# Performance work log

Hardware: AMD Instinct MI355X
Metric: run time of the kernel (lower is better)

Reference implementation:

```python
"""Two-layer hybrid diffusion / flow-matching backbone over latent tokens with a context prefix.

Inputs:
  x      (BATCH, SEQ, D_MODEL)      noisy latent tokens, flattened grid (row = t // GRID_W, col = t % GRID_W)
  c      (BATCH, D_MODEL)           per-sample conditioning (timestep + pooled condition)
  ctx    (BATCH, CTX_LEN, D_MODEL)  context tokens (un-noised prefix, no positions)
  c_ctx  (D_MODEL,)                 learned modulation vector used for context tokens
  remaining arrays: per-layer weights stacked along a leading DEPTH axis, plus final_g.
Output:
  (BATCH, SEQ, D_MODEL) latent stream after the final RMSNorm.

Per layer (same weights for context and latent tokens):
  adaLN (shift, scale, gate) x 2 <- SiLU(cond) @ w_mod + b_mod   (cond = c for latent, c_ctx for context)
  sub-layer 1: RMSNorm -> modulate -> one combined input projection whose columns feed
     [S5 channels | MLA kv latent | MLA rotary key | MLA q latent | Hyena v,x1,x2 | 3 branch gates]
     branch A: bidirectional order-2 Hyena (width-3 short conv, implicit long filters applied via FFT)
     branch B: bidirectional grouped S5 (complex diagonal ZOH, associative scan, D skip, GLU);
               each latent scan starts from the final context state of the same direction
     branch C: multi-head latent attention; latent queries attend in one softmax to latent + context keys;
               decoupled rotary key with 2-D axial positions on latent tokens only
     each branch -> D_MODEL, per-channel sigmoid gates, sum, output projection, gated residual
  sub-layer 2: RMSNorm -> modulate -> SwiGLU with width-3 depthwise conv over positions -> gated residual
Context tokens read only context tokens in every mixer.
"""
import math
import jax
import jax.numpy as jnp
from jax import lax

D_MODEL = 1024
BATCH = 8
SEQ = 8192
DEPTH = 2

GRID_W = 64
CTX_LEN = 256
EPS = 1e-6

HY_WIDTH = 384
HY_ORDER = 2
HY_BANDS = 8
HY_FEAT = 1 + 2 * HY_BANDS
HY_FILTER_HIDDEN = 64
HY_FILTER_OUT = 2 * HY_ORDER * HY_WIDTH
HY_MIN_DECAY = -math.log(1e-2) / 1.5
HY_MAX_DECAY = -math.log(1e-2) / 0.3

S5_WIDTH = 384
S5_GROUP = 16
S5_GROUPS = S5_WIDTH // S5_GROUP
S5_STATE = 64
S5_MIN_STEP = 1e-3
S5_MAX_STEP = 1e-1

MLA_HEADS = 8
MLA_NOPE = 64
MLA_ROPE = 32
MLA_V = 64
MLA_Q_LORA = 512
MLA_KV_LORA = 256
MLA_WIDTH = MLA_HEADS * MLA_V
MLA_SCALE = (MLA_NOPE + MLA_ROPE) ** -0.5
ROPE_THETA = 10000.0
Q_BLOCK = 128

FFN_HIDDEN = 2816

N_BRANCH = 3
COL_S5 = 0
COL_KV = COL_S5 + S5_WIDTH
COL_KR = COL_KV + MLA_KV_LORA
COL_Q = COL_KR + MLA_ROPE
COL_HY = COL_Q + MLA_Q_LORA
COL_GATE = COL_HY + (HY_ORDER + 1) * HY_WIDTH
IN_WIDTH = COL_GATE + N_BRANCH * D_MODEL
CTX_SIDE_COLS = COL_Q


def rmsnorm(x, g):
    xf = x.astype(jnp.float32)
    y = xf * lax.rsqrt(jnp.mean(xf * xf, axis=-1, keepdims=True) + EPS)
    return (y * g.astype(jnp.float32)).astype(x.dtype)


def dwconv3(x, w, b):
    xp = jnp.pad(x, ((0, 0), (1, 1), (0, 0)))
    return xp[:, :-2] * w[0] + xp[:, 1:-1] * w[1] + xp[:, 2:] * w[2] + b


def hyena_filters(L, f_w1, f_b1, f_w2, f_b2, f_w3, f_freq, f_decay):
    t = jnp.arange(L, dtype=jnp.float32)[:, None]
    t_norm = t / L
    bands = jnp.arange(1, HY_BANDS + 1, dtype=jnp.float32)
    ang = (2.0 * math.pi / L) * t * bands
    feats = jnp.concatenate([t_norm, jnp.cos(ang), jnp.sin(ang)], axis=-1)
    freq = f_freq.astype(jnp.float32)
    z = jnp.sin(freq * (feats @ f_w1.astype(jnp.float32) + f_b1.astype(jnp.float32)))
    z = jnp.sin(freq * (z @ f_w2.astype(jnp.float32) + f_b2.astype(jnp.float32)))
    h = (z @ f_w3.astype(jnp.float32)) * jnp.exp(-t_norm * jnp.abs(f_decay.astype(jnp.float32)))
    h = h.reshape(L, 2, HY_ORDER, HY_WIDTH)
    h = h / jnp.sum(jnp.abs(h), axis=(0, 1), keepdims=True)
    return h[:, 0], h[:, 1]


def bidir_long_conv(u, hf, hb, bias):
    L = u.shape[1]
    C = u.shape[2]
    taps = jnp.concatenate([hf, jnp.zeros((1, C), hf.dtype), hb[:0:-1]], axis=0)
    u_f = jnp.fft.rfft(u.astype(jnp.float32), n=2 * L, axis=1)
    t_f = jnp.fft.rfft(taps, n=2 * L, axis=0)
    y = jnp.fft.irfft(u_f * t_f[None], n=2 * L, axis=1)[:, :L]
    return (y + u.astype(jnp.float32) * bias.astype(jnp.float32)).astype(u.dtype)


def hyena(p, conv_w, conv_b, hf, hb, bias):
    z = dwconv3(p, conv_w, conv_b)
    parts = jnp.split(z, HY_ORDER + 1, axis=-1)
    u = parts[0]
    for o in range(HY_ORDER):
        u = parts[o + 1] * bidir_long_conv(u, hf[:, o], hb[:, o], bias[o])
    return u


def s5_discretize(lam_re, lam_im, log_step, b_re, b_im):
    lam = lax.complex(lam_re.astype(jnp.float32), lam_im.astype(jnp.float32))
    step = jnp.exp(log_step.astype(jnp.float32))[:, None]
    a_bar = jnp.exp(lam * step)
    b_bar = ((a_bar - 1.0) / lam)[..., None] * lax.complex(b_re.astype(jnp.float32), b_im.astype(jnp.float32))
    return a_bar, b_bar


def _linear_recurrence_combine(left, right):
    a_l, b_l = left
    a_r, b_r = right
    return a_r * a_l, a_r * b_l + b_r


def s5_states(u, a_bar, b_bar, h0):
    L = u.shape[1]
    bu = jnp.einsum('blgc,gnc->blgn', u.astype(jnp.complex64), b_bar)
    if h0 is not None:
        bu = bu.at[:, 0].add(a_bar * h0)
    a = jnp.broadcast_to(a_bar, (1, L) + a_bar.shape)
    _, h = lax.associative_scan(_linear_recurrence_combine, (a, bu), axis=1)
    return h


def s5_readout(h, c_mat):
    return jnp.real(jnp.einsum('blgn,gcn->blgc', h, c_mat))


def s5_glu(y, w_glu):
    y = jax.nn.gelu(y)
    a, g = jnp.split(y @ w_glu.astype(jnp.float32), 2, axis=-1)
    return a * jax.nn.sigmoid(g)


def _flip(s, flip):
    return s[:, ::-1] if flip else s


def s5_branch(u, uc, lam_re, lam_im, log_step, b_re, b_im, c_re, c_im, d_skip, w_glu, with_ctx_out):
    B, L, _ = u.shape
    Lc = uc.shape[1]
    uf = u.astype(jnp.float32)
    ucf = uc.astype(jnp.float32)
    ug = uf.reshape(B, L, S5_GROUPS, S5_GROUP)
    ucg = ucf.reshape(B, Lc, S5_GROUPS, S5_GROUP)
    d32 = d_skip.astype(jnp.float32)
    y = d32 * uf
    yc = d32 * ucf if with_ctx_out else None
    for d in range(2):
        a_bar, b_bar = s5_discretize(lam_re[d], lam_im[d], log_step[d], b_re[d], b_im[d])
        c_mat = lax.complex(c_re[d].astype(jnp.float32), c_im[d].astype(jnp.float32))
        flip = d == 1
        hc = s5_states(_flip(ucg, flip), a_bar, b_bar, None)
        h = s5_states(_flip(ug, flip), a_bar, b_bar, hc[:, -1])
        y = y + _flip(s5_readout(h, c_mat), flip).reshape(B, L, S5_WIDTH)
        if with_ctx_out:
            yc = yc + _flip(s5_readout(hc, c_mat), flip).reshape(B, Lc, S5_WIDTH)
    out = s5_glu(y, w_glu).astype(u.dtype)
    out_c = s5_glu(yc, w_glu).astype(uc.dtype) if with_ctx_out else None
    return out, out_c


def axial_rope_tables(L):
    rows = L // GRID_W
    row = jnp.repeat(jnp.arange(rows, dtype=jnp.float32), GRID_W)
    col = jnp.tile(jnp.arange(GRID_W, dtype=jnp.float32), rows)
    n_ax = MLA_ROPE // 4
    inv = ROPE_THETA ** (-jnp.arange(n_ax, dtype=jnp.float32) / n_ax)
    ang = jnp.concatenate([row[:, None] * inv, col[:, None] * inv], axis=-1)
    return jnp.cos(ang), jnp.sin(ang)


def apply_rope(x, cos, sin):
    half = x.shape[-1] // 2
    x1 = x[..., :half].astype(jnp.float32)
    x2 = x[..., half:].astype(jnp.float32)
    c = cos[None, :, None, :]
    s = sin[None, :, None, :]
    return jnp.concatenate([x1 * c - x2 * s, x1 * s + x2 * c], axis=-1).astype(x.dtype)


def mla_keys_values(p_kv, p_kr, g_kv, w_ukv, rope):
    B, L, _ = p_kv.shape
    kv = (rmsnorm(p_kv, g_kv) @ w_ukv).reshape(B, L, MLA_HEADS, MLA_NOPE + MLA_V)
    k_nope, v = kv[..., :MLA_NOPE], kv[..., MLA_NOPE:]
    k_rope = p_kr[:, :, None, :]
    if rope is not None:
        k_rope = apply_rope(k_rope, rope[0], rope[1])
    k = jnp.concatenate([k_nope, jnp.broadcast_to(k_rope, (B, L, MLA_HEADS, MLA_ROPE))], axis=-1)
    return k, v


def mla_queries(p_q, g_q, w_uq, rope):
    B, L, _ = p_q.shape
    q = (rmsnorm(p_q, g_q) @ w_uq).reshape(B, L, MLA_HEADS, MLA_NOPE + MLA_ROPE)
    q_nope, q_rope = q[..., :MLA_NOPE], q[..., MLA_NOPE:]
    if rope is not None:
        q_rope = apply_rope(q_rope, rope[0], rope[1])
    return jnp.concatenate([q_nope, q_rope], axis=-1) * MLA_SCALE


def attention(q, k, v):
    s = jnp.einsum('bqhd,bkhd->bhqk', q, k, preferred_element_type=jnp.float32)
    p = jax.nn.softmax(s, axis=-1)
    return jnp.einsum('bhqk,bkhd->bqhd', p.astype(v.dtype), v)


def blocked_attention(q, k, v):
    B, L, H, Dk = q.shape
    nb = L // Q_BLOCK
    qb = q.reshape(B, nb, Q_BLOCK, H, Dk).transpose(1, 0, 2, 3, 4)
    ob = lax.map(lambda q_blk: attention(q_blk, k, v), qb)
    return ob.transpose(1, 0, 2, 3, 4).reshape(B, L, H, ob.shape[-1])


def merge_branches(p_gate, y_hy, y_s5, y_mla, w_br_hy, w_br_s5, w_br_mla, w_o):
    g_hy, g_s5, g_mla = jnp.split(jax.nn.sigmoid(p_gate), N_BRANCH, axis=-1)
    merged = g_hy * (y_hy @ w_br_hy) + g_s5 * (y_s5 @ w_br_s5) + g_mla * (y_mla @ w_br_mla)
    return merged @ w_o


def conv_ffn(h, w_up, conv_w, conv_b, w_down):
    a = dwconv3(h @ w_up, conv_w, conv_b)
    u, g = jnp.split(a, 2, axis=-1)
    return (jax.nn.silu(u) * g) @ w_down


def setup_inputs(seed: int = 0) -> dict:
    key = jax.random.key(seed)
    ks = iter(jax.random.split(key, 64))

    def nrm(shape, scale):
        return jax.random.normal(next(ks), shape, jnp.float32) * scale

    def gain(shape):
        return 1.0 + nrm(shape, 0.01)

    D = D_MODEL
    G, N, CG = S5_GROUPS, S5_STATE, S5_GROUP
    HID = HY_FILTER_HIDDEN
    n_idx = jnp.arange(N, dtype=jnp.float32)
    return {
        "x": nrm((BATCH, SEQ, D), 1.0),
        "c": nrm((BATCH, D), 1.0),
        "ctx": nrm((BATCH, CTX_LEN, D), 1.0),
        "c_ctx": nrm((D,), 1.0),
        "w_mod": nrm((DEPTH, D, 6 * D), 0.5 * D ** -0.5),
        "b_mod": nrm((DEPTH, 6 * D), 0.01),
        "norm1_g": gain((DEPTH, D)),
        "norm2_g": gain((DEPTH, D)),
        "w_in": nrm((DEPTH, D, IN_WIDTH), D ** -0.5),
        "hy_conv_w": nrm((DEPTH, 3, (HY_ORDER + 1) * HY_WIDTH), 3 ** -0.5),
        "hy_conv_b": nrm((DEPTH, (HY_ORDER + 1) * HY_WIDTH), 0.01),
        "hy_f_w1": nrm((DEPTH, HY_FEAT, HID), HY_FEAT ** -0.5),
        "hy_f_b1": nrm((DEPTH, HID), 0.1),
        "hy_f_w2": nrm((DEPTH, HID, HID), HID ** -0.5),
        "hy_f_b2": nrm((DEPTH, HID), 0.1),
        "hy_f_w3": nrm((DEPTH, HID, HY_FILTER_OUT), HID ** -0.5),
        "hy_f_freq": 1.0 + nrm((DEPTH, HID), 0.1),
        "hy_f_decay": jax.random.uniform(next(ks), (DEPTH, HY_FILTER_OUT), jnp.float32, HY_MIN_DECAY, HY_MAX_DECAY),
        "hy_bias": nrm((DEPTH, HY_ORDER, HY_WIDTH), 1.0),
        "s5_lam_re": -0.5 + nrm((DEPTH, 2, G, N), 0.01),
        "s5_lam_im": math.pi * n_idx + nrm((DEPTH, 2, G, N), 0.01),
        "s5_log_step": jax.random.uniform(next(ks), (DEPTH, 2, G), jnp.float32, math.log(S5_MIN_STEP), math.log(S5_MAX_STEP)),
        "s5_b_re": nrm((DEPTH, 2, G, N, CG), (2 * CG) ** -0.5),
        "s5_b_im": nrm((DEPTH, 2, G, N, CG), (2 * CG) ** -0.5),
        "s5_c_re": nrm((DEPTH, 2, G, CG, N), N ** -0.5),
        "s5_c_im": nrm((DEPTH, 2, G, CG, N), N ** -0.5),
        "s5_d": nrm((DEPTH, S5_WIDTH), 1.0),
        "s5_w_glu": nrm((DEPTH, S5_WIDTH, 2 * S5_WIDTH), S5_WIDTH ** -0.5),
        "mla_g_q": gain((DEPTH, MLA_Q_LORA)),
        "mla_w_uq": nrm((DEPTH, MLA_Q_LORA, MLA_HEADS * (MLA_NOPE + MLA_ROPE)), MLA_Q_LORA ** -0.5),
        "mla_g_kv": gain((DEPTH, MLA_KV_LORA)),
        "mla_w_ukv": nrm((DEPTH, MLA_KV_LORA, MLA_HEADS * (MLA_NOPE + MLA_V)), MLA_KV_LORA ** -0.5),
        "w_br_hy": nrm((DEPTH, HY_WIDTH, D), HY_WIDTH ** -0.5),
        "w_br_s5": nrm((DEPTH, S5_WIDTH, D), S5_WIDTH ** -0.5),
        "w_br_mla": nrm((DEPTH, MLA_WIDTH, D), MLA_WIDTH ** -0.5),
        "w_o": nrm((DEPTH, D, D), D ** -0.5),
        "ffn_w_up": nrm((DEPTH, D, 2 * FFN_HIDDEN), D ** -0.5),
        "ffn_conv_w": nrm((DEPTH, 3, 2 * FFN_HIDDEN), 3 ** -0.5),
        "ffn_conv_b": nrm((DEPTH, 2 * FFN_HIDDEN), 0.01),
        "ffn_w_down": nrm((DEPTH, FFN_HIDDEN, D), FFN_HIDDEN ** -0.5),
        "final_g": gain((D,)),
    }


def reference(x, c, ctx, c_ctx, w_mod, b_mod, norm1_g, norm2_g, w_in, hy_conv_w, hy_conv_b,
              hy_f_w1, hy_f_b1, hy_f_w2, hy_f_b2, hy_f_w3, hy_f_freq, hy_f_decay, hy_bias,
              s5_lam_re, s5_lam_im, s5_log_step, s5_b_re, s5_b_im, s5_c_re, s5_c_im, s5_d, s5_w_glu,
              mla_g_q, mla_w_uq, mla_g_kv, mla_w_ukv, w_br_hy, w_br_s5, w_br_mla, w_o,
              ffn_w_up, ffn_conv_w, ffn_conv_b, ffn_w_down, final_g):
    B, L, _ = x.shape
    Lc = ctx.shape[1]
    rope = axial_rope_tables(L)
    xc = ctx
    for i in range(DEPTH):
        ctx_out = i < DEPTH - 1
        mod = (jax.nn.silu(c) @ w_mod[i] + b_mod[i])[:, None, :]
        mod_c = jax.nn.silu(c_ctx) @ w_mod[i] + b_mod[i]
        sh1, sc1, g1, sh2, sc2, g2 = jnp.split(mod, 6, axis=-1)
        sh1c, sc1c, g1c, sh2c, sc2c, g2c = jnp.split(mod_c, 6, axis=-1)

        h = rmsnorm(x, norm1_g[i]) * (1.0 + sc1) + sh1
        hc = rmsnorm(xc, norm1_g[i]) * (1.0 + sc1c) + sh1c
        p = h @ w_in[i]
        pc = hc @ (w_in[i] if ctx_out else w_in[i][:, :CTX_SIDE_COLS])

        y_s5, yc_s5 = s5_branch(p[..., COL_S5:COL_KV], pc[..., COL_S5:COL_KV],
                                s5_lam_re[i], s5_lam_im[i], s5_log_step[i], s5_b_re[i], s5_b_im[i],
                                s5_c_re[i], s5_c_im[i], s5_d[i], s5_w_glu[i], ctx_out)

        k_lat, v_lat = mla_keys_values(p[..., COL_KV:COL_KR], p[..., COL_KR:COL_Q], mla_g_kv[i], mla_w_ukv[i], rope)
        k_ctx, v_ctx = mla_keys_values(pc[..., COL_KV:COL_KR], pc[..., COL_KR:COL_Q], mla_g_kv[i], mla_w_ukv[i], None)
        q_lat = mla_queries(p[..., COL_Q:COL_HY], mla_g_q[i], mla_w_uq[i], rope)
        y_mla = blocked_attention(q_lat, jnp.concatenate([k_lat, k_ctx], axis=1),
                                  jnp.concatenate([v_lat, v_ctx], axis=1)).reshape(B, L, MLA_WIDTH)

        filt = (hy_f_w1[i], hy_f_b1[i], hy_f_w2[i], hy_f_b2[i], hy_f_w3[i], hy_f_freq[i], hy_f_decay[i])
        hf, hb = hyena_filters(L, *filt)
        y_hy = hyena(p[..., COL_HY:COL_GATE], hy_conv_w[i], hy_conv_b[i], hf, hb, hy_bias[i])

        x = x + g1 * merge_branches(p[..., COL_GATE:], y_hy, y_s5, y_mla,
                                    w_br_hy[i], w_br_s5[i], w_br_mla[i], w_o[i])

        if ctx_out:
            hfc, hbc = hyena_filters(Lc, *filt)
            yc_hy = hyena(pc[..., COL_HY:COL_GATE], hy_conv_w[i], hy_conv_b[i], hfc, hbc, hy_bias[i])
            q_ctx = mla_queries(pc[..., COL_Q:COL_HY], mla_g_q[i], mla_w_uq[i], None)
            yc_mla = attention(q_ctx, k_ctx, v_ctx).reshape(B, Lc, MLA_WIDTH)
            xc = xc + g1c * merge_branches(pc[..., COL_GATE:], yc_hy, yc_s5, yc_mla,
                                           w_br_hy[i], w_br_s5[i], w_br_mla[i], w_o[i])

        x = x + g2 * conv_ffn(rmsnorm(x, norm2_g[i]) * (1.0 + sc2) + sh2,
                              ffn_w_up[i], ffn_conv_w[i], ffn_conv_b[i], ffn_w_down[i])
        if ctx_out:
            xc = xc + g2c * conv_ffn(rmsnorm(xc, norm2_g[i]) * (1.0 + sc2c) + sh2c,
                                     ffn_w_up[i], ffn_conv_w[i], ffn_conv_b[i], ffn_w_down[i])
    return rmsnorm(x, final_g)
```

## Files before the change

kernel.hip:

```cpp
#include <hip/hip_runtime.h>
#include <hip/hip_cooperative_groups.h>
#include <cstdio>
namespace cg = cooperative_groups;

typedef _Float16 h16;
typedef _Float16 h16x8 __attribute__((ext_vector_type(8)));
typedef _Float16 h16x4 __attribute__((ext_vector_type(4)));
typedef float f32x4 __attribute__((ext_vector_type(4)));
typedef float f32x16 __attribute__((ext_vector_type(16)));
#define DI __device__ __forceinline__

constexpr int DM = 1024, NBATCH = 8, SEQ = 8192, CTXL = 256, TLAT = 65536, TCTX = 2048, TT = 67584;
constexpr int KEYS = SEQ + CTXL;
constexpr int NTHREADS = 256;
constexpr float EPS = 1e-6f;
constexpr float QSCALE = 0.10206207261596575f * 1.4426950408889634f;

constexpr long WT_WIN = 0, WT_WGATE = WT_WIN + 2432L * 1024, WT_UKV = WT_WGATE + 3072L * 1024, WT_UQ = WT_UKV + 1024L * 256,
               WT_GLU = WT_UQ + 1024L * 512, WT_BRHY = WT_GLU + 768L * 384, WT_BRS5 = WT_BRHY + 1024L * 384,
               WT_BRMLA = WT_BRS5 + 1024L * 384, WT_WO = WT_BRMLA + 1024L * 512, WT_UP = WT_WO + 1024L * 1024,
               WT_DOWN = WT_UP + 5632L * 1024, WT_LAYER = WT_DOWN + 1024L * 2816;
constexpr size_t al256(size_t x) { return (x + 255) / 256 * 256; }
constexpr size_t OFF_WT = 0;
constexpr size_t OFF_H1 = al256(OFF_WT + 2 * WT_LAYER * 2);
constexpr size_t OFF_U = al256(OFF_H1 + (size_t)TT * 1024 * 2);
constexpr size_t OFF_KVLAT = al256(OFF_U + (size_t)TT * 384 * 2);
constexpr size_t OFF_QLAT = al256(OFF_KVLAT + (size_t)TT * 256 * 2);
constexpr size_t OFF_PHY = al256(OFF_QLAT + (size_t)TT * 512 * 2);
constexpr size_t OFF_PHYC = al256(OFF_PHY + (size_t)NBATCH * 1152 * SEQ * 2);
constexpr size_t OFF_Q = al256(OFF_PHYC + (size_t)NBATCH * 1152 * CTXL * 2);
constexpr size_t OFF_K = al256(OFF_Q + (size_t)64 * KEYS * 96 * 2);
constexpr size_t OFF_VT = al256(OFF_K + (size_t)64 * KEYS * 96 * 2);
constexpr size_t OFF_YS5PRE = al256(OFF_VT + (size_t)64 * 64 * KEYS * 2);
constexpr size_t OFF_YHY = al256(OFF_YS5PRE + (size_t)TT * 384 * 2);
constexpr size_t OFF_FILT = al256(OFF_YHY + (size_t)TT * 384 * 2);
constexpr size_t OFF_TAPSC = al256(OFF_FILT + (size_t)768 * 2 * SEQ * 8);
constexpr size_t OFF_E = al256(OFF_TAPSC + (size_t)768 * 2 * CTXL * 4);
constexpr size_t OFF_XC = al256(OFF_E + (size_t)NBATCH * 2 * 24 * 132 * 64 * 8);
constexpr size_t OFF_MOD = al256(OFF_XC + (size_t)TCTX * 1024 * 4);
constexpr size_t OFF_Z2 = al256(OFF_MOD + (size_t)2 * 9 * 6144 * 4);
constexpr size_t OFF_Z2C = al256(OFF_Z2 + (size_t)2 * SEQ * 64 * 4);
constexpr size_t OFF_S5A = al256(OFF_Z2C + (size_t)2 * CTXL * 64 * 4);
constexpr size_t OFF_S5A64 = al256(OFF_S5A + (size_t)2 * 2 * 24 * 64 * 8);
constexpr size_t OFF_S5B = al256(OFF_S5A64 + (size_t)2 * 2 * 24 * 64 * 8);
constexpr size_t OFF_S5C = al256(OFF_S5B + (size_t)2 * 2 * 24 * 64 * 16 * 8);
constexpr size_t OFF_ROPE = al256(OFF_S5C + (size_t)2 * 2 * 24 * 16 * 128 * 2);
constexpr size_t OFF_END = al256(OFF_ROPE + (size_t)SEQ * 16 * 8);
constexpr size_t OFF_YS5 = OFF_U, OFF_YMLA = OFF_QLAT, OFF_MERGED = OFF_Q, OFF_F = OFF_U, OFF_H2 = OFF_H1;
static_assert(OFF_END <= (size_t)1024 * 1024 * 1024, "workspace over 1 GiB");
static_assert(OFF_F + (size_t)TT * 2816 * 2 <= OFF_FILT, "f alias overruns");
static_assert(OFF_MERGED + (size_t)TT * 1024 * 2 <= OFF_VT, "merged alias overruns");

constexpr int SMEM_BYTES = 73728 + 2048;

struct Params {
  const float* in[41];
  float* out;
  char* ws;
  unsigned long long pad_;
};
enum { I_X = 0, I_C, I_CTX, I_CCTX, I_WMOD, I_BMOD, I_N1G, I_N2G, I_WIN, I_HCW, I_HCB, I_FW1, I_FB1, I_FW2, I_FB2, I_FW3, I_FFREQ,
       I_FDECAY, I_HBIAS, I_LAMRE, I_LAMIM, I_LOGSTEP, I_BRE, I_BIM, I_CRE, I_CIM, I_S5D, I_WGLU, I_GQ, I_WUQ, I_GKV, I_WUKV,
       I_WBRHY, I_WBRS5, I_WBRMLA, I_WO, I_WUP, I_FCW, I_FCB, I_WDOWN, I_FINALG };

DI int tidx() { int t = threadIdx.x; asm volatile("" : "+v"(t)); return t; }
DI int opaque_tid() { return tidx(); }
DI float sigmoidf_(float x) { return 1.f / (1.f + __expf(-x)); }
DI float siluf_(float x) { return x / (1.f + __expf(-x)); }
DI float geluf_(float x) { float z = 0.7978845608028654f * (x + 0.044715f * x * x * x); float t = 1.f - 2.f / (1.f + __expf(2.f * z)); return 0.5f * x * (1.f + t); }
DI float wave_sum(float v) { for (int o = 32; o > 0; o >>= 1) v += __shfl_xor(v, o); return v; }
DI float wave_max(float v) { for (int o = 32; o > 0; o >>= 1) v = fmaxf(v, __shfl_xor(v, o)); return v; }
DI void dsincos(double x, double& s, double& c) {
  const double TWO_PI = 6.283185307179586476925287;
  double r = x - TWO_PI * rint(x / TWO_PI);
  double r2 = r * r, ts = r, tc = 1.0; s = r; c = 1.0;
  for (int k = 1; k <= 15; ++k) { tc = -tc * r2 / (double)((2 * k - 1) * (2 * k)); c += tc; ts = -ts * r2 / (double)((2 * k) * (2 * k + 1)); s += ts; }
}
DI float2 twid(float f) { return make_float2(__builtin_amdgcn_cosf(f), __builtin_amdgcn_sinf(f)); }
DI float2 cmul(float2 a, float2 b) { return make_float2(a.x * b.x - a.y * b.y, a.x * b.y + a.y * b.x); }

struct Tok { int b, pos, ctx, mrow; };
DI Tok tokinfo(int t) { Tok k; if (t < TLAT) { k.b = t >> 13; k.pos = t & 8191; k.ctx = 0; k.mrow = k.b; } else { int u = t - TLAT; k.b = u >> 8; k.pos = u & 255; k.ctx = 1; k.mrow = 8; } return k; }

struct Stg { uint4 a0, a1, a2, a3, b0, b1, b2, b3; };
DI uint4 ld_or_zero(const h16* p, bool ok) { uint4 v = make_uint4(0, 0, 0, 0); if (ok) v = *reinterpret_cast<const uint4*>(p); return v; }
DI void g_load(Stg& s, const h16* __restrict__ Ap, const h16* __restrict__ Bp, long a32, long b32, int k0, int srow, int a_lo, int a_hi) {
  s.a0 = ld_or_zero(Ap + k0, srow >= a_lo && srow < a_hi);
  s.a1 = ld_or_zero(Ap + a32 + k0, srow + 32 >= a_lo && srow + 32 < a_hi);
  s.a2 = ld_or_zero(Ap + 2 * a32 + k0, srow + 64 >= a_lo && srow + 64 < a_hi);
  s.a3 = ld_or_zero(Ap + 3 * a32 + k0, srow + 96 >= a_lo && srow + 96 < a_hi);
  s.b0 = *reinterpret_cast<const uint4*>(Bp + k0); s.b1 = *reinterpret_cast<const uint4*>(Bp + b32 + k0);
  s.b2 = *reinterpret_cast<const uint4*>(Bp + 2 * b32 + k0); s.b3 = *reinterpret_cast<const uint4*>(Bp + 3 * b32 + k0);
}
DI void s_write(char* sw, const Stg& s) {
  *reinterpret_cast<uint4*>(sw) = s.a0; *reinterpret_cast<uint4*>(sw + 32 * 144) = s.a1; *reinterpret_cast<uint4*>(sw + 64 * 144) = s.a2; *reinterpret_cast<uint4*>(sw + 96 * 144) = s.a3;
  *reinterpret_cast<uint4*>(sw + 18432) = s.b0; *reinterpret_cast<uint4*>(sw + 18432 + 32 * 144) = s.b1; *reinterpret_cast<uint4*>(sw + 18432 + 64 * 144) = s.b2; *reinterpret_cast<uint4*>(sw + 18432 + 96 * 144) = s.b3;
}
DI void mma_step(f32x4 (&acc)[4][4], const char* sra, const char* srb) {
#pragma unroll
  for (int ks = 0; ks < 2; ++ks) {
    h16x8 af[4], bf[4];
#pragma unroll
    for (int m = 0; m < 4; ++m) af[m] = *reinterpret_cast<const h16x8*>(sra + m * 16 * 144 + ks * 64);
#pragma unroll
    for (int n = 0; n < 4; ++n) bf[n] = *reinterpret_cast<const h16x8*>(srb + n * 16 * 144 + ks * 64);
#pragma unroll
    for (int m = 0; m < 4; ++m)
#pragma unroll
      for (int n = 0; n < 4; ++n) acc[m][n] = __builtin_amdgcn_mfma_f32_16x16x32_f16(af[m], bf[n], acc[m][n], 0, 0, 0);
  }
}
DI void gemm_kloop(f32x4 (&acc)[4][4], const h16* __restrict__ A, long lda, int a_lo, int a_hi,
                   const h16* __restrict__ Bt, long ldb, int K, char* smem, int tid) {
  const int lane = tid & 63, wid = tid >> 6, wr = wid >> 1, wc = wid & 1, fr = lane & 15, fq = lane >> 4;
  Stg s0, s1;
  const int srow = tid >> 3, skc = tid & 7;
  const h16* Ap = A + (long)srow * lda + skc * 8; const h16* Bp = Bt + (long)srow * ldb + skc * 8;
  const long a32 = 32 * lda, b32 = 32 * ldb;
  char* sw = smem + srow * 144 + skc * 16;
  const char* sra = smem + (wr * 64 + fr) * 144 + fq * 16; const char* srb = smem + 18432 + (wc * 64 + fr) * 144 + fq * 16;
  const int nk = K >> 6;
  g_load(s0, Ap, Bp, a32, b32, 0, srow, a_lo, a_hi); g_load(s1, Ap, Bp, a32, b32, 64, srow, a_lo, a_hi);
  s_write(sw, s0); __syncthreads();
  for (int kt = 0; kt < nk; kt += 2) {
    if (kt + 2 < nk) g_load(s0, Ap, Bp, a32, b32, (kt + 2) << 6, srow, a_lo, a_hi);
    mma_step(acc, sra, srb);
    s_write(sw + 36864, s1);
    __syncthreads();
    if (kt + 3 < nk) g_load(s1, Ap, Bp, a32, b32, (kt + 3) << 6, srow, a_lo, a_hi);
    mma_step(acc, sra + 36864, srb + 36864);
    if (kt + 2 < nk) s_write(sw, s0);
    __syncthreads();
  }
}
struct TileWalk { int lb, nlb, m0, Mx, NT, nfull; };
DI TileWalk tw_init(int MT, int NT) { TileWalk w; w.lb = blockIdx.x >> 3; w.nlb = gridDim.x >> 3; w.Mx = MT >> 3; w.m0 = (blockIdx.x & 7) * w.Mx; w.NT = NT; w.nfull = (w.Mx >> 3) * 8 * NT; return w; }
DI int tw_count(const TileWalk& w) { return w.Mx * w.NT; }
DI void tw_decode(const TileWalk& w, int idx, int& mt, int& nt) {
  if (idx < w.nfull) { const int mg = idx / (8 * w.NT), r = idx % (8 * w.NT); nt = r >> 3; mt = w.m0 + mg * 8 + (r & 7); }
  else { const int rem = w.Mx & 7, r = idx - w.nfull; nt = r / rem; mt = w.m0 + (w.Mx & ~7) + r % rem; }
}
DI void acc_zero(f32x4 (&acc)[4][4]) {
#pragma unroll
  for (int m = 0; m < 4; ++m)
#pragma unroll
    for (int n = 0; n < 4; ++n) acc[m][n] = f32x4{0.f, 0.f, 0.f, 0.f};
}
DI void row_rms(const h16* __restrict__ A, long lda, int K, float* rs) {
  const int tid = tidx(), row = tid >> 1, half = tid & 1;
  const h16* p = A + (long)row * lda + half * (K >> 1);
  float ss = 0.f;
  for (int k = 0; k < (K >> 1); k += 8) {
    h16x8 v = *reinterpret_cast<const h16x8*>(p + k);
#pragma unroll
    for (int j = 0; j < 8; ++j) { float f = (float)v[j]; ss += f * f; }
  }
  ss += __shfl_xor(ss, 1);
  if (half == 0) rs[row] = rsqrtf(ss / (float)K + EPS);
}
DI int map_interleave(int n, int half) { int tile = n >> 7, r = n & 127, sub = r >> 4, fr = r & 15; int j = tile * 64 + (sub >> 1) * 16 + fr; return (sub & 1) ? half + j : j; }
DI int map_col(int mat, int n) {
  switch (mat) {
    case 0: if (n < 640) return n; if (n < 2304) return n + 32; if (n < 2336) return n - 2304 + 640; return -1;
    case 1: return 2336 + n;
    case 3: { int h = n >> 7, j = n & 127; return j < 96 ? h * 96 + j : -1; }
    case 4: return map_interleave(n, 384);
    case 9: return map_interleave(n, 2816);
    default: return n;
  }
}
struct MatDesc { const float* src; const float* scale; long dst; int K, Nmy, Nsrc; };
DI MatDesc get_mat(const Params& P, int layer, int mat) {
  MatDesc d; d.scale = nullptr;
  switch (mat) {
    case 0: d.src = P.in[I_WIN] + (long)layer * 1024 * 5408; d.dst = WT_WIN; d.K = 1024; d.Nmy = 2432; d.Nsrc = 5408; break;
    case 1: d.src = P.in[I_WIN] + (long)layer * 1024 * 5408; d.dst = WT_WGATE; d.K = 1024; d.Nmy = 3072; d.Nsrc = 5408; break;
    case 2: d.src = P.in[I_WUKV] + (long)layer * 256 * 1024; d.dst = WT_UKV; d.K = 256; d.Nmy = 1024; d.Nsrc = 1024; d.scale = P.in[I_GKV] + layer * 256; break;
    case 3: d.src = P.in[I_WUQ] + (long)layer * 512 * 768; d.dst = WT_UQ; d.K = 512; d.Nmy = 1024; d.Nsrc = 768; d.scale = P.in[I_GQ] + layer * 512; break;
    case 4: d.src = P.in[I_WGLU] + (long)layer * 384 * 768; d.dst = WT_GLU; d.K = 384; d.Nmy = 768; d.Nsrc = 768; break;
    case 5: d.src = P.in[I_WBRHY] + (long)layer * 384 * 1024; d.dst = WT_BRHY; d.K = 384; d.Nmy = 1024; d.Nsrc = 1024; break;
    case 6: d.src = P.in[I_WBRS5] + (long)layer * 384 * 1024; d.dst = WT_BRS5; d.K = 384; d.Nmy = 1024; d.Nsrc = 1024; break;
    case 7: d.src = P.in[I_WBRMLA] + (long)layer * 512 * 1024; d.dst = WT_BRMLA; d.K = 512; d.Nmy = 1024; d.Nsrc = 1024; break;
    case 8: d.src = P.in[I_WO] + (long)layer * 1024 * 1024; d.dst = WT_WO; d.K = 1024; d.Nmy = 1024; d.Nsrc = 1024; break;
    case 9: d.src = P.in[I_WUP] + (long)layer * 1024 * 5632; d.dst = WT_UP; d.K = 1024; d.Nmy = 5632; d.Nsrc = 5632; break;
    default: d.src = P.in[I_WDOWN] + (long)layer * 2816 * 1024; d.dst = WT_DOWN; d.K = 2816; d.Nmy = 1024; d.Nsrc = 1024; break;
  }
  return d;
}
constexpr int WT_TILES_PER_LAYER = 608 + 768 + 64 + 128 + 72 + 96 + 96 + 128 + 256 + 1408 + 704;
DI void item_wt(const Params& P, int item, char* smem) {
  const int layer = item / WT_TILES_PER_LAYER; int r = item % WT_TILES_PER_LAYER;
  const int cnt[11] = {608, 768, 64, 128, 72, 96, 96, 128, 256, 1408, 704};
  int mat = 0;
#pragma unroll
  for (int i = 0; i < 10; ++i) { if (mat == i && r >= cnt[i]) { r -= cnt[i]; mat = i + 1; } }
  MatDesc d = get_mat(P, layer, mat);
  const int kt = d.K >> 6, n0 = (r / kt) * 64, k0 = (r % kt) * 64;
  float* tile = reinterpret_cast<float*>(smem);
  h16* dst = reinterpret_cast<h16*>(P.ws + OFF_WT) + (long)layer * WT_LAYER + d.dst;
  const int tid = tidx(), lx = tid & 63, ly = tid >> 6;
  const int sc = map_col(mat, n0 + lx);
#pragma unroll 4
  for (int i = 0; i < 16; ++i) { int kk = i * 4 + ly; tile[kk * 65 + lx] = sc >= 0 ? d.src[(long)(k0 + kk) * d.Nsrc + sc] : 0.f; }
  __syncthreads();
  const float s = d.scale ? d.scale[k0 + lx] : 1.f;
#pragma unroll 4
  for (int i = 0; i < 16; ++i) { int nn = i * 4 + ly; dst[(long)(n0 + nn) * d.K + k0 + lx] = (h16)(tile[lx * 65 + nn] * s); }
  __syncthreads();
}
DI void item_mod(const Params& P, int item, char* smem) {
  const int layer = item / 96, n0 = (item % 96) * 64;
  float* s = reinterpret_cast<float*>(smem);
  float* part = s + 9 * 1024;
  const int tid = tidx(), lane = tid & 63, wid = tid >> 6;
  for (int i = tid; i < 9 * 1024; i += NTHREADS) { float v = i < 8192 ? P.in[I_C][i] : P.in[I_CCTX][i - 8192]; s[i] = siluf_(v); }
  __syncthreads();
  const float* w = P.in[I_WMOD] + (long)layer * 1024 * 6144 + n0 + lane;
  float acc[9];
#pragma unroll
  for (int r = 0; r < 9; ++r) acc[r] = 0.f;
  for (int k = wid * 256; k < wid * 256 + 256; ++k) {
    const float wv = w[(long)k * 6144];
#pragma unroll
    for (int r = 0; r < 9; ++r) acc[r] += s[r * 1024 + k] * wv;
  }
#pragma unroll
  for (int r = 0; r < 9; ++r) part[(wid * 9 + r) * 64 + lane] = acc[r];
  __syncthreads();
  float* mod = reinterpret_cast<float*>(P.ws + OFF_MOD) + (long)layer * 9 * 6144;
  for (int i = tid; i < 9 * 64; i += NTHREADS) {
    const int r = i >> 6, c = i & 63;
    mod[r * 6144 + n0 + c] = part[(0 * 9 + r) * 64 + c] + part[(1 * 9 + r) * 64 + c] + part[(2 * 9 + r) * 64 + c] + part[(3 * 9 + r) * 64 + c] + P.in[I_BMOD][layer * 6144 + n0 + c];
  }
  __syncthreads();
}
DI void item_hymlp(const Params& P, int item, char* smem) {
  const int layer = item / 132; int r = item % 132;
  const int isc = r >= 128; const int Lf = isc ? CTXL : SEQ; const int t0 = (isc ? r - 128 : r) * 64;
  float* z1 = reinterpret_cast<float*>(smem);
  const int tid = tidx(), tl = tid >> 2, h0 = (tid & 3) * 16; const int t = t0 + tl;
  const float* w1 = P.in[I_FW1] + layer * 17 * 64; const float* b1 = P.in[I_FB1] + layer * 64;
  const float* w2 = P.in[I_FW2] + layer * 64 * 64; const float* b2 = P.in[I_FB2] + layer * 64; const float* fq = P.in[I_FFREQ] + layer * 64;
  float feat[17]; feat[0] = (float)t / (float)Lf;
#pragma unroll
  for (int k = 1; k <= 8; ++k) { float rev = (float)((t * k) % Lf) / (float)Lf; feat[k] = __builtin_amdgcn_cosf(rev); feat[8 + k] = __builtin_amdgcn_sinf(rev); }
#pragma unroll 4
  for (int j = 0; j < 16; ++j) {
    const int h = h0 + j; float a = b1[h];
#pragma unroll
    for (int f = 0; f < 17; ++f) a += feat[f] * w1[f * 64 + h];
    z1[tl * 65 + h] = __sinf(fq[h] * a);
  }
  __syncthreads();
  float* z2 = isc ? reinterpret_cast<float*>(P.ws + OFF_Z2C) + (long)layer * CTXL * 64 : reinterpret_cast<float*>(P.ws + OFF_Z2) + (long)layer * SEQ * 64;
  float a2[16];
#pragma unroll
  for (int j = 0; j < 16; ++j) a2[j] = b2[h0 + j];
  for (int k = 0; k < 64; ++k) {
    const float zv = z1[tl * 65 + k];
#pragma unroll
    for (int j = 0; j < 16; ++j) a2[j] += zv * w2[k * 64 + h0 + j];
  }
#pragma unroll
  for (int j = 0; j < 16; ++j) z2[(long)t * 64 + h0 + j] = __sinf(fq[h0 + j] * a2[j]);
  __syncthreads();
}
DI void item_s5disc(const Params& P, int item) {
  const int layer = item / 12, dir = (item % 12) / 6, gb = item % 6;
  const int tid = tidx(), g = gb * 4 + (tid >> 6), n = tid & 63;
  const int ld = layer * 2 + dir; const long gi = (long)ld * 24 + g;
  const double lre = P.in[I_LAMRE][gi * 64 + n], lim = P.in[I_LAMIM][gi * 64 + n];
  const double step = exp((double)P.in[I_LOGSTEP][gi]);
  double sn, cs; dsincos(lim * step, sn, cs);
  const double mag = exp(lre * step);
  const double are = mag * cs, aim = mag * sn;
  const double nr = are - 1.0, ni = aim, den = lre * lre + lim * lim;
  const double fre = (nr * lre + ni * lim) / den, fim = (ni * lre - nr * lim) / den;
  float2* A = reinterpret_cast<float2*>(P.ws + OFF_S5A); float2* A64 = reinterpret_cast<float2*>(P.ws + OFF_S5A64);
  A[gi * 64 + n] = make_float2((float)are, (float)aim);
  double pr = are, pi = aim;
  for (int i = 0; i < 6; ++i) { double t = pr * pr - pi * pi; pi = 2.0 * pr * pi; pr = t; }
  A64[gi * 64 + n] = make_float2((float)pr, (float)pi);
  float2* Bb = reinterpret_cast<float2*>(P.ws + OFF_S5B) + (gi * 64 + n) * 16;
  const float* bre = P.in[I_BRE] + (gi * 64 + n) * 16; const float* bim = P.in[I_BIM] + (gi * 64 + n) * 16;
  for (int c = 0; c < 16; ++c) { double br = bre[c], bi = bim[c]; Bb[c] = make_float2((float)(fre * br - fim * bi), (float)(fre * bi + fim * br)); }
  h16* Ct = reinterpret_cast<h16*>(P.ws + OFF_S5C) + gi * 16 * 128;
  const float* cre = P.in[I_CRE] + gi * 16 * 64; const float* cim = P.in[I_CIM] + gi * 16 * 64;
  for (int c = 0; c < 16; ++c) { Ct[c * 128 + n] = (h16)cre[c * 64 + n]; Ct[c * 128 + 64 + n] = (h16)(-cim[c * 64 + n]); }
}
DI void item_rope(const Params& P, int item) {
  const int idx = item * NTHREADS + tidx(); const int pos = idx >> 4, i = idx & 15;
  const double inv[8] = {1.0, 0.31622776601683794, 0.1, 0.031622776601683794, 0.01, 0.0031622776601683794, 0.001, 0.00031622776601683794};
  double iv = 1.0;
#pragma unroll
  for (int k = 0; k < 8; ++k) if ((i & 7) == k) iv = inv[k];
  const double ang = (double)(i < 8 ? (pos >> 6) : (pos & 63)) * iv;
  double s, c; dsincos(ang, s, c);
  reinterpret_cast<float2*>(P.ws + OFF_ROPE)[idx] = make_float2((float)c, (float)s);
}
constexpr int PRO_N_WT = 2 * WT_TILES_PER_LAYER, PRO_N_MOD = 192, PRO_N_HY = 264, PRO_N_S5 = 24, PRO_N_ROPE = 512;
DI void phase_prologue(const Params& P, char* smem) {
  const int total = PRO_N_MOD + PRO_N_HY + PRO_N_S5 + PRO_N_ROPE + PRO_N_WT;
  for (int it = blockIdx.x; it < total; it += gridDim.x) {
    int i = it;
    if (i < PRO_N_MOD) { item_mod(P, i, smem); continue; } i -= PRO_N_MOD;
    if (i < PRO_N_HY) { item_hymlp(P, i, smem); continue; } i -= PRO_N_HY;
    if (i < PRO_N_S5) { item_s5disc(P, i); continue; } i -= PRO_N_S5;
    if (i < PRO_N_ROPE) { item_rope(P, i); continue; } i -= PRO_N_ROPE;
    item_wt(P, i, smem);
  }
}

DI const float* xrow_src(const Params& P, int layer_stage, int t) {
  if (t < TLAT) return (layer_stage == 0 ? P.in[I_X] : P.out) + (long)t * 1024;
  return (layer_stage == 0 ? P.in[I_CTX] : reinterpret_cast<const float*>(P.ws + OFF_XC)) + (long)(t - TLAT) * 1024;
}
DI float* xrow_dst(const Params& P, int t) {
  if (t < TLAT) return P.out + (long)t * 1024;
  return reinterpret_cast<float*>(P.ws + OFF_XC) + (long)(t - TLAT) * 1024;
}
DI void normmod_rows(const Params& P, int layer, int which, int stage, int ntok, int item, int nitems_stride) {
  const int tid = tidx(), lane = tid & 63, wid = tid >> 6;
  const float* g = P.in[which ? I_N2G : I_N1G] + layer * 1024;
  const float* mod = reinterpret_cast<const float*>(P.ws + OFF_MOD) + (long)layer * 9 * 6144;
  h16* H = reinterpret_cast<h16*>(P.ws + OFF_H1);
  for (int rg = item; rg * 4 < ntok; rg += nitems_stride) {
    const int t = rg * 4 + wid;
    const Tok k = tokinfo(t);
    const float* xr = xrow_src(P, stage, t);
    const float* sh = mod + k.mrow * 6144 + (which ? 3 : 0) * 1024; const float* sc = sh + 1024;
    float4 v[4]; float ss = 0.f;
#pragma unroll
    for (int i = 0; i < 4; ++i) { v[i] = *reinterpret_cast<const float4*>(xr + i * 256 + lane * 4); ss += v[i].x * v[i].x + v[i].y * v[i].y + v[i].z * v[i].z + v[i].w * v[i].w; }
    ss = wave_sum(ss);
    const float r = rsqrtf(ss * (1.f / 1024.f) + EPS);
#pragma unroll
    for (int i = 0; i < 4; ++i) {
      const int c = i * 256 + lane * 4;
      const float4 gg = *reinterpret_cast<const float4*>(g + c), s1 = *reinterpret_cast<const float4*>(sc + c), s0 = *reinterpret_cast<const float4*>(sh + c);
      h16x4 o;
      o[0] = (h16)(v[i].x * r * gg.x * (1.f + s1.x) + s0.x); o[1] = (h16)(v[i].y * r * gg.y * (1.f + s1.y) + s0.y);
      o[2] = (h16)(v[i].z * r * gg.z * (1.f + s1.z) + s0.z); o[3] = (h16)(v[i].w * r * gg.w * (1.f + s1.w) + s0.w);
      *reinterpret_cast<h16x4*>(H + (long)t * 1024 + c) = o;
    }
  }
}
DI void phase_final(const Params& P) {
  const int lane = tidx() & 63, wid = tidx() >> 6;
  const float* g = P.in[I_FINALG];
  for (int rg = blockIdx.x; rg * 4 < TLAT; rg += gridDim.x) {
    float* xr = P.out + (long)(rg * 4 + wid) * 1024;
    float4 v[4]; float ss = 0.f;
#pragma unroll
    for (int i = 0; i < 4; ++i) { v[i] = *reinterpret_cast<const float4*>(xr + i * 256 + lane * 4); ss += v[i].x * v[i].x + v[i].y * v[i].y + v[i].z * v[i].z + v[i].w * v[i].w; }
    ss = wave_sum(ss);
    const float r = rsqrtf(ss * (1.f / 1024.f) + EPS);
#pragma unroll
    for (int i = 0; i < 4; ++i) {
      const int c = i * 256 + lane * 4; const float4 gg = *reinterpret_cast<const float4*>(g + c);
      *reinterpret_cast<float4*>(xr + c) = make_float4(v[i].x * r * gg.x, v[i].y * r * gg.y, v[i].z * r * gg.z, v[i].w * r * gg.w);
    }
  }
}
template <int S> DI void fft_dif_pass(float2* X, int h) {
  const int hs = h >> (S - 1);
#pragma unroll 1
  for (int item = tidx(); item < (8192 >> S); item += NTHREADS) {
    const int j = item % hs, blk = item / hs, i0 = blk * 2 * h + j;
    float2 v[1 << S];
#pragma unroll
    for (int k = 0; k < (1 << S); ++k) v[k] = X[i0 + k * hs];
#pragma unroll
    for (int q = 0; q < S; ++q) {
      const int hq = h >> q, dist = 1 << (S - 1 - q);
#pragma unroll
      for (int k = 0; k < (1 << S); ++k) {
        if (k & dist) continue;
        const float2 a = v[k], b = v[k + dist];
        const int e = j + (k & (dist - 1)) * hs;
        v[k] = make_float2(a.x + b.x, a.y + b.y);
        v[k + dist] = cmul(make_float2(a.x - b.x, a.y - b.y), twid(-(float)e / (float)(2 * hq)));
      }
    }
#pragma unroll
    for (int k = 0; k < (1 << S); ++k) X[i0 + k * hs] = v[k];
  }
  __syncthreads();
}
template <int S> DI void fft_dit_pass(float2* X, int hs) {
  const int hmax = hs << (S - 1);
#pragma unroll 1
  for (int item = tidx(); item < (8192 >> S); item += NTHREADS) {
    const int j = item % hs, blk = item / hs, i0 = blk * 2 * hmax + j;
    float2 v[1 << S];
#pragma unroll
    for (int k = 0; k < (1 << S); ++k) v[k] = X[i0 + k * hs];
#pragma unroll
    for (int q = 0; q < S; ++q) {
      const int hq = hs << q, dist = 1 << q;
#pragma unroll
      for (int k = 0; k < (1 << S); ++k) {
        if (k & dist) continue;
        const int e = j + (k & (dist - 1)) * hs;
        const float2 a = v[k], b = cmul(v[k + dist], twid((float)e / (float)(2 * hq)));
        v[k] = make_float2(a.x + b.x, a.y + b.y);
        v[k + dist] = make_float2(a.x - b.x, a.y - b.y);
      }
    }
#pragma unroll
    for (int k = 0; k < (1 << S); ++k) X[i0 + k * hs] = v[k];
  }
  __syncthreads();
}
DI void fft_fwd(float2* X) { fft_dif_pass<3>(X, 4096); fft_dif_pass<3>(X, 512); fft_dif_pass<3>(X, 64); fft_dif_pass<2>(X, 8); fft_dif_pass<2>(X, 2); }
DI void fft_inv(float2* X) { fft_dit_pass<2>(X, 1); fft_dit_pass<2>(X, 4); fft_dit_pass<3>(X, 16); fft_dit_pass<3>(X, 128); fft_dit_pass<3>(X, 1024); }

DI float block_sum(float v, float* red) {
  v = wave_sum(v);
  __syncthreads();
  if ((tidx() & 63) == 0) red[tidx() >> 6] = v;
  __syncthreads();
  const float r = red[0] + red[1] + red[2] + red[3];
  __syncthreads();
  return r;
}
DI void item_filter(const Params& P, int layer, int oc, char* smem) {
  float2* X = reinterpret_cast<float2*>(smem); float* red = reinterpret_cast<float*>(smem + 65536);
  const int tid = tidx();
  const float* z2 = reinterpret_cast<const float*>(P.ws + OFF_Z2) + (long)layer * SEQ * 64;
  const float* w3 = P.in[I_FW3] + (long)layer * 64 * 1536; const float* dec = P.in[I_FDECAY] + layer * 1536;
  const int colf = oc, colb = 768 + oc;
  const float df = fabsf(dec[colf]), db = fabsf(dec[colb]);
  float lsum = 0.f;
#pragma unroll 2
  for (int i = 0; i < 32; ++i) {
    const int t = tid + 256 * i; const float* zr = z2 + (long)t * 64;
    float af = 0.f, ab = 0.f;
#pragma unroll 8
    for (int k = 0; k < 64; ++k) { const float z = zr[k]; af += z * w3[k * 1536 + colf]; ab += z * w3[k * 1536 + colb]; }
    const float tn = (float)t * (1.f / 8192.f);
    af *= __expf(-tn * df); ab *= __expf(-tn * db);
    lsum += fabsf(af) + fabsf(ab);
    X[t] = make_float2(af, ab);
  }
  const float nrm = block_sum(lsum, red);
  const float sc = 0.5f / 8192.f / nrm;
  float ev[32];
  float2* F = reinterpret_cast<float2*>(P.ws + OFF_FILT) + (long)oc * 2 * 8192;
#pragma unroll
  for (int i = 0; i < 32; ++i) {
    const int n = tid + 256 * i; const float lo = X[n].x; const float hi = n > 0 ? X[8192 - n].y : 0.f;
    ev[i] = (lo + hi) * sc; F[8192 + n] = make_float2((lo - hi) * sc, 0.f);
  }
  __syncthreads();
#pragma unroll
  for (int i = 0; i < 32; ++i) X[tid + 256 * i] = make_float2(ev[i], 0.f);
  __syncthreads();
  fft_fwd(X);
#pragma unroll 4
  for (int i = 0; i < 32; ++i) F[tid + 256 * i] = X[tid + 256 * i];
  __syncthreads();
#pragma unroll 4
  for (int i = 0; i < 32; ++i) { const int n = tid + 256 * i; const float d = F[8192 + n].x; const float2 w = twid(-(float)n * (1.f / 16384.f)); X[n] = make_float2(d * w.x, d * w.y); }
  __syncthreads();
  fft_fwd(X);
#pragma unroll 4
  for (int i = 0; i < 32; ++i) F[8192 + tid + 256 * i] = X[tid + 256 * i];
  __syncthreads();
}
DI void item_filter_ctx(const Params& P, int layer, int oc, char* smem) {
  float* red = reinterpret_cast<float*>(smem);
  const int t = tidx();
  const float* zr = reinterpret_cast<const float*>(P.ws + OFF_Z2C) + (long)layer * CTXL * 64 + t * 64;
  const float* w3 = P.in[I_FW3] + (long)layer * 64 * 1536; const float* dec = P.in[I_FDECAY] + layer * 1536;
  float af = 0.f, ab = 0.f;
  for (int k = 0; k < 64; ++k) { const float z = zr[k]; af += z * w3[k * 1536 + oc]; ab += z * w3[k * 1536 + 768 + oc]; }
  const float tn = (float)t * (1.f / 256.f);
  af *= __expf(-tn * fabsf(dec[oc])); ab *= __expf(-tn * fabsf(dec[768 + oc]));
  const float nrm = block_sum(fabsf(af) + fabsf(ab), red);
  float* T = reinterpret_cast<float*>(P.ws + OFF_TAPSC) + (long)oc * 512;
  T[t] = af / nrm; T[256 + t] = ab / nrm;
}

DI void phase_norm1(const Params& P, int layer, char* smem) {
  const int nfilt = 768 + (layer == 0 ? 768 : 0);
  for (int it = blockIdx.x; it < nfilt; it += gridDim.x) {
    if (it < 768) item_filter(P, layer, it, smem); else item_filter_ctx(P, layer, it - 768, smem);
  }
  normmod_rows(P, layer, 0, layer, TT, blockIdx.x, gridDim.x);
}

DI void phase_gemm_in(const Params& P, int layer, char* smem) {
  const int tid = tidx(), lane = tid & 63, wid = tid >> 6, wr = wid >> 1, wc = wid & 1, fr = lane & 15, fq = lane >> 4;
  const h16* H = reinterpret_cast<const h16*>(P.ws + OFF_H1);
  const h16* W = reinterpret_cast<const h16*>(P.ws + OFF_WT) + (long)layer * WT_LAYER + WT_WIN;
  h16* U = reinterpret_cast<h16*>(P.ws + OFF_U); h16* KV = reinterpret_cast<h16*>(P.ws + OFF_KVLAT); h16* QL = reinterpret_cast<h16*>(P.ws + OFF_QLAT);
  h16* PHY = reinterpret_cast<h16*>(P.ws + OFF_PHY); h16* PHYC = reinterpret_cast<h16*>(P.ws + OFF_PHYC); h16* Kb = reinterpret_cast<h16*>(P.ws + OFF_K);
  const float2* rope = reinterpret_cast<const float2*>(P.ws + OFF_ROPE);
  constexpr int NT = 19, MT = TT / 128;
  const TileWalk tw = tw_init(MT, NT);
  for (int tile = tw.lb; tile < tw_count(tw); tile += tw.nlb) {
    int mt, nt; tw_decode(tw, tile, mt, nt);
    f32x4 acc[4][4]; acc_zero(acc);
    gemm_kloop(acc, H + (long)mt * 128 * 1024, 1024, 0, 128, W + (long)nt * 128 * 1024, 1024, 1024, smem, opaque_tid());
    const int t0 = mt * 128; const Tok tk = tokinfo(t0);
    if (nt < 9) {
      h16* dst; int ld, cb;
      if (nt < 3) { dst = U; ld = 384; cb = nt * 128; } else if (nt < 5) { dst = KV; ld = 256; cb = (nt - 3) * 128; } else { dst = QL; ld = 512; cb = (nt - 5) * 128; }
#pragma unroll
      for (int m = 0; m < 4; ++m)
#pragma unroll
        for (int n = 0; n < 4; ++n)
#pragma unroll
          for (int j = 0; j < 4; ++j) dst[(long)(t0 + wr * 64 + m * 16 + fq * 4 + j) * ld + cb + wc * 64 + n * 16 + fr] = (h16)acc[m][n][j];
    } else if (nt < 18) {
      h16* base = tk.ctx ? PHYC + (long)tk.b * 1152 * CTXL : PHY + (long)tk.b * 1152 * SEQ; const int lp = tk.ctx ? CTXL : SEQ;
#pragma unroll
      for (int m = 0; m < 4; ++m)
#pragma unroll
        for (int n = 0; n < 4; ++n) {
          const int ch = (nt - 9) * 128 + wc * 64 + n * 16 + fr; const int pos = tk.pos + wr * 64 + m * 16 + fq * 4;
          h16x4 o; o[0] = (h16)acc[m][n][0]; o[1] = (h16)acc[m][n][1]; o[2] = (h16)acc[m][n][2]; o[3] = (h16)acc[m][n][3];
          *reinterpret_cast<h16x4*>(base + (long)ch * lp + pos) = o;
        }
    } else if (wc == 0) {
#pragma unroll
      for (int m = 0; m < 4; ++m)
#pragma unroll
        for (int j = 0; j < 4; ++j) {
          const int pos = tk.pos + wr * 64 + m * 16 + fq * 4 + j; const int key = tk.ctx ? SEQ + pos : pos;
          float x1 = acc[m][0][j], x2 = acc[m][1][j];
          if (!tk.ctx) { const float2 cs = rope[pos * 16 + fr]; const float y1 = x1 * cs.x - x2 * cs.y, y2 = x1 * cs.y + x2 * cs.x; x1 = y1; x2 = y2; }
#pragma unroll
          for (int h = 0; h < 8; ++h) { h16* kr = Kb + ((long)(tk.b * 8 + h) * KEYS + key) * 96 + 64; kr[fr] = (h16)x1; kr[16 + fr] = (h16)x2; }
        }
    }
  }
}
DI void item_kv(const Params& P, int layer, int tile, char* smem) {
  const int tid = tidx(), lane = tid & 63, wid = tid >> 6, wr = wid >> 1, wc = wid & 1, fr = lane & 15, fq = lane >> 4;
  const int mt = tile >> 3, hd = tile & 7; const int t0 = mt * 128; const Tok tk = tokinfo(t0);
  const h16* A = reinterpret_cast<const h16*>(P.ws + OFF_KVLAT) + (long)t0 * 256;
  const h16* W = reinterpret_cast<const h16*>(P.ws + OFF_WT) + (long)layer * WT_LAYER + WT_UKV + (long)hd * 128 * 256;
  float* rs = reinterpret_cast<float*>(smem + 73728);
  row_rms(A, 256, 256, rs);
  f32x4 acc[4][4]; acc_zero(acc);
  gemm_kloop(acc, A, 256, 0, 128, W, 256, 256, smem, opaque_tid());
  h16* Kb = reinterpret_cast<h16*>(P.ws + OFF_K) + (long)(tk.b * 8 + hd) * KEYS * 96;
  h16* Vt = reinterpret_cast<h16*>(P.ws + OFF_VT) + (long)(tk.b * 8 + hd) * 64 * KEYS;
  const int key0 = (tk.ctx ? SEQ : 0) + tk.pos;
#pragma unroll
  for (int m = 0; m < 4; ++m) {
    const int r0 = wr * 64 + m * 16 + fq * 4;
    const float s0 = rs[r0], s1 = rs[r0 + 1], s2 = rs[r0 + 2], s3 = rs[r0 + 3];
#pragma unroll
    for (int n = 0; n < 4; ++n) {
      const int col = n * 16 + fr;
      if (wc == 0) {
        Kb[(long)(key0 + r0 + 0) * 96 + col] = (h16)(acc[m][n][0] * s0); Kb[(long)(key0 + r0 + 1) * 96 + col] = (h16)(acc[m][n][1] * s1);
        Kb[(long)(key0 + r0 + 2) * 96 + col] = (h16)(acc[m][n][2] * s2); Kb[(long)(key0 + r0 + 3) * 96 + col] = (h16)(acc[m][n][3] * s3);
      } else {
        h16x4 o; o[0] = (h16)(acc[m][n][0] * s0); o[1] = (h16)(acc[m][n][1] * s1); o[2] = (h16)(acc[m][n][2] * s2); o[3] = (h16)(acc[m][n][3] * s3);
        *reinterpret_cast<h16x4*>(Vt + (long)col * KEYS + key0 + r0) = o;
      }
    }
  }
  __syncthreads();
}
DI void item_q(const Params& P, int layer, int tile, char* smem) {
  const int tid = tidx(), lane = tid & 63, wid = tid >> 6, wr = wid >> 1, wc = wid & 1, fr = lane & 15, fq = lane >> 4;
  const int mt = tile >> 3, hd = tile & 7; const int t0 = mt * 128; const Tok tk = tokinfo(t0);
  const h16* A = reinterpret_cast<const h16*>(P.ws + OFF_QLAT) + (long)t0 * 512;
  const h16* W = reinterpret_cast<const h16*>(P.ws + OFF_WT) + (long)layer * WT_LAYER + WT_UQ + (long)hd * 128 * 512;
  float* rs = reinterpret_cast<float*>(smem + 73728);
  row_rms(A, 512, 512, rs);
  f32x4 acc[4][4]; acc_zero(acc);
  gemm_kloop(acc, A, 512, 0, 128, W, 512, 512, smem, opaque_tid());
  h16* Qb = reinterpret_cast<h16*>(P.ws + OFF_Q) + (long)(tk.b * 8 + hd) * KEYS * 96;
  const float2* rope = reinterpret_cast<const float2*>(P.ws + OFF_ROPE);
  const int q0 = (tk.ctx ? SEQ : 0) + tk.pos;
#pragma unroll
  for (int m = 0; m < 4; ++m)
#pragma unroll
    for (int j = 0; j < 4; ++j) {
      const int r = wr * 64 + m * 16 + fq * 4 + j; const float s = rs[r] * QSCALE;
      h16* qr = Qb + (long)(q0 + r) * 96;
      if (wc == 0) {
#pragma unroll
        for (int n = 0; n < 4; ++n) qr[n * 16 + fr] = (h16)(acc[m][n][j] * s);
      } else {
        float x1 = acc[m][0][j], x2 = acc[m][1][j];
        if (!tk.ctx) { const float2 cs = rope[(tk.pos + r) * 16 + fr]; const float y1 = x1 * cs.x - x2 * cs.y, y2 = x1 * cs.y + x2 * cs.x; x1 = y1; x2 = y2; }
        qr[64 + fr] = (h16)(x1 * s); qr[80 + fr] = (h16)(x2 * s);
      }
    }
  __syncthreads();
}
DI int s5_chunk_base(int b, int dir, int si) {
  if (si < 4) { const int cc = dir ? 3 - si : si; return TLAT + b * CTXL + cc * 64; }
  const int lc = dir ? 127 - (si - 4) : si - 4; return b * SEQ + lc * 64;
}
DI void s5_stage_u(const h16* __restrict__ U, int tokbase, int g, float* us) {
  const int lane = tidx() & 63;
  const h16* p = U + (long)(tokbase + lane) * 384 + g * 16;
  const h16x8 v0 = *reinterpret_cast<const h16x8*>(p), v1 = *reinterpret_cast<const h16x8*>(p + 8);
#pragma unroll
  for (int j = 0; j < 8; ++j) { us[lane * 16 + j] = (float)v0[j]; us[lane * 16 + 8 + j] = (float)v1[j]; }
}
DI void item_s5_pass1(const Params& P, int layer, int wtask, char* smem) {
  const int lane = tidx() & 63, wid = tidx() >> 6;
  float* us = reinterpret_cast<float*>(smem + wid * 12800);
  const int si = wtask % 132; int r = wtask / 132; const int g = r % 24; r /= 24; const int dir = r & 1, b = r >> 1;
  const long gi = (long)(layer * 2 + dir) * 24 + g;
  const float2 a = reinterpret_cast<const float2*>(P.ws + OFF_S5A)[gi * 64 + lane];
  const float2* Bb = reinterpret_cast<const float2*>(P.ws + OFF_S5B) + (gi * 64 + lane) * 16;
  float bre[16], bim[16];
#pragma unroll
  for (int c = 0; c < 16; ++c) { const float2 v = Bb[c]; bre[c] = v.x; bim[c] = v.y; }
  s5_stage_u(reinterpret_cast<const h16*>(P.ws + OFF_U), s5_chunk_base(b, dir, si), g, us);
  float hr = 0.f, hi = 0.f;
#pragma unroll 4
  for (int s = 0; s < 64; ++s) {
    const int tau = dir ? 63 - s : s;
    const float4* up = reinterpret_cast<const float4*>(us + tau * 16);
    float br = 0.f, bi = 0.f;
#pragma unroll
    for (int q = 0; q < 4; ++q) { const float4 u = up[q];
      br += bre[q * 4] * u.x + bre[q * 4 + 1] * u.y + bre[q * 4 + 2] * u.z + bre[q * 4 + 3] * u.w;
      bi += bim[q * 4] * u.x + bim[q * 4 + 1] * u.y + bim[q * 4 + 2] * u.z + bim[q * 4 + 3] * u.w; }
    const float nr = a.x * hr - a.y * hi + br, ni = a.x * hi + a.y * hr + bi; hr = nr; hi = ni;
  }
  reinterpret_cast<float2*>(P.ws + OFF_E)[((long)((b * 2 + dir) * 24 + g) * 132 + si) * 64 + lane] = make_float2(hr, hi);
}

DI float hy_dw(const h16* __restrict__ p, int t, int Ls, float w0, float w1, float w2, float bias) {
  const float xm = t > 0 ? (float)p[t - 1] : 0.f, x0 = (float)p[t], xp = t + 1 < Ls ? (float)p[t + 1] : 0.f;
  return xm * w0 + x0 * w1 + xp * w2 + bias;
}
DI void item_hyena(const Params& P, int layer, int task, char* smem) {
  float2* X = reinterpret_cast<float2*>(smem);
  const int tid = tidx(); const int pair = task / 384, c = task % 384;
  const h16* PH0 = reinterpret_cast<const h16*>(P.ws + OFF_PHY) + (long)(2 * pair) * 1152 * SEQ;
  const h16* PH1 = PH0 + (long)1152 * SEQ;
  const float* cw = P.in[I_HCW] + layer * 3 * 1152; const float* cb = P.in[I_HCB] + layer * 1152;
  const float2* F = reinterpret_cast<const float2*>(P.ws + OFF_FILT);
  float2* SCR = reinterpret_cast<float2*>(P.ws + OFF_YS5PRE) + (long)blockIdx.x * 12288;
  float2* SCR2 = SCR + 8192;
  const float vw0 = cw[c], vw1 = cw[1152 + c], vw2 = cw[2304 + c], vbb = cb[c];
  const h16* pv0 = PH0 + (long)c * SEQ; const h16* pv1 = PH1 + (long)c * SEQ;
  float2 ye[16]; int tq;
#pragma unroll 1
  for (int o = 0; o < 2; ++o) {
    const float2* Te = F + (long)(o * 384 + c) * 2 * 8192; const float2* To = Te + 8192;
    float ts = 1.f / 16384.f; asm volatile("" : "+v"(ts));
{ tq = tid; asm volatile("" : "+v"(tq)); }
#pragma unroll 8
    for (int i = 0; i < 32; ++i) { const int t = tq + 256 * i;
      X[t] = o == 0 ? make_float2(hy_dw(pv0, t, SEQ, vw0, vw1, vw2, vbb), hy_dw(pv1, t, SEQ, vw0, vw1, vw2, vbb)) : SCR[t]; }
    __syncthreads();
    fft_fwd(X);
{ tq = tid; asm volatile("" : "+v"(tq)); }
#pragma unroll 8
    for (int i = 0; i < 32; ++i) { const int n = tq + 256 * i; X[n] = cmul(X[n], Te[n]); }
    __syncthreads();
    fft_inv(X);
{ tq = tid; asm volatile("" : "+v"(tq)); }
#pragma unroll
    for (int i = 0; i < 16; ++i) { ye[i] = X[tq + 256 * i]; SCR2[tq + 256 * i] = X[tq + 4096 + 256 * i]; }
    __syncthreads();
{ tq = tid; asm volatile("" : "+v"(tq)); }
#pragma unroll 8
    for (int i = 0; i < 32; ++i) { const int t = tq + 256 * i;
      const float2 zz = o == 0 ? make_float2(hy_dw(pv0, t, SEQ, vw0, vw1, vw2, vbb), hy_dw(pv1, t, SEQ, vw0, vw1, vw2, vbb)) : SCR[t];
      X[t] = cmul(zz, twid(-(float)t * ts)); }
    __syncthreads();
    fft_fwd(X);
{ tq = tid; asm volatile("" : "+v"(tq)); }
#pragma unroll 8
    for (int i = 0; i < 32; ++i) { const int n = tq + 256 * i; X[n] = cmul(X[n], To[n]); }
    __syncthreads();
    fft_inv(X);
    asm volatile("" : "+v"(ts));
{ tq = tid; asm volatile("" : "+v"(tq)); }
#pragma unroll
    for (int i = 0; i < 16; ++i) { const int t = tq + 256 * i; const float2 yo = cmul(X[t], twid((float)t * ts)); X[t] = make_float2(ye[i].x + yo.x, ye[i].y + yo.y); }
{ tq = tid; asm volatile("" : "+v"(tq)); }
#pragma unroll 2
    for (int i = 0; i < 16; ++i) { const int t = tq + 4096 + 256 * i; const float2 yo = cmul(X[t], twid((float)t * ts)); const float2 y2 = SCR2[tq + 256 * i]; X[t] = make_float2(y2.x + yo.x, y2.y + yo.y); }
    const int gc = (o + 1) * 384 + c;
    const float w0 = cw[gc], w1 = cw[1152 + gc], w2 = cw[2304 + gc], bb = cb[gc];
    const float bias = P.in[I_HBIAS][(layer * 2 + o) * 384 + c];
    const h16* pg0 = PH0 + (long)gc * SEQ; const h16* pg1 = PH1 + (long)gc * SEQ;
    h16* Y = reinterpret_cast<h16*>(P.ws + OFF_YHY);
{ tq = tid; asm volatile("" : "+v"(tq)); }
#pragma unroll 8
    for (int i = 0; i < 32; ++i) {
      const int t = tq + 256 * i;
      const float2 lc = X[t];
      const float2 zz = o == 0 ? make_float2(hy_dw(pv0, t, SEQ, vw0, vw1, vw2, vbb), hy_dw(pv1, t, SEQ, vw0, vw1, vw2, vbb)) : SCR[t];
      const float gx = hy_dw(pg0, t, SEQ, w0, w1, w2, bb), gy = hy_dw(pg1, t, SEQ, w0, w1, w2, bb);
      const float2 res = make_float2(gx * (lc.x + bias * zz.x), gy * (lc.y + bias * zz.y));
      if (o == 0) SCR[t] = res;
      else { Y[((long)(2 * pair) * SEQ + t) * 384 + c] = (h16)res.x; Y[((long)(2 * pair + 1) * SEQ + t) * 384 + c] = (h16)res.y; }
    }
    __syncthreads();
  }
}
DI void item_hyena_ctx(const Params& P, int layer, int task, char* smem) {
  float* su = reinterpret_cast<float*>(smem); float* sf = su + 256; float* sb = sf + 256;
  const int t = tidx(); const int b = task / 384, c = task % 384;
  const h16* PH = reinterpret_cast<const h16*>(P.ws + OFF_PHYC) + (long)b * 1152 * CTXL;
  const float* cw = P.in[I_HCW] + layer * 3 * 1152; const float* cb = P.in[I_HCB] + layer * 1152;
  float u = hy_dw(PH + (long)c * CTXL, t, CTXL, cw[c], cw[1152 + c], cw[2304 + c], cb[c]);
  for (int o = 0; o < 2; ++o) {
    const float* T = reinterpret_cast<const float*>(P.ws + OFF_TAPSC) + (long)(o * 384 + c) * 512;
    __syncthreads();
    su[t] = u; sf[t] = T[t]; sb[t] = T[256 + t];
    __syncthreads();
    float y = 0.f;
    for (int s = 0; s <= t; ++s) y += sf[t - s] * su[s];
    for (int s = t + 1; s < 256; ++s) y += sb[s - t] * su[s];
    const int gc = (o + 1) * 384 + c;
    const float gx = hy_dw(PH + (long)gc * CTXL, t, CTXL, cw[gc], cw[1152 + gc], cw[2304 + gc], cb[gc]);
    u = gx * (y + P.in[I_HBIAS][(layer * 2 + o) * 384 + c] * u);
  }
  reinterpret_cast<h16*>(P.ws + OFF_YHY)[((long)TLAT + b * CTXL + t) * 384 + c] = (h16)u;
  __syncthreads();
}

#ifndef PROBE_HY
#define PROBE_HY 0
#endif
#ifndef PROBE_S5
#define PROBE_S5 0
#endif
DI int first_item(int base) { const int g = (int)gridDim.x; return (((int)blockIdx.x - base) % g + g) % g; }
DI void phase_mix1(const Params& P, int layer, char* smem) {
  const int n_hy = 4 * 384, n_hyc = layer == 0 ? 8 * 384 : 0;
  const int n_kv = (TT / 128) * 8, n_q = (layer == 0 ? TT / 128 : TLAT / 128) * 8;
  const int n_s5 = (NBATCH * 2 * 24 * 132) / 4;
  const int g = gridDim.x;
#pragma unroll 1
  for (int rep = 0; rep < 1 + PROBE_HY; ++rep)
#pragma unroll 1
  for (int i = first_item(0); i < n_hy; i += g) item_hyena(P, layer, i, smem);
  asm volatile("" ::: "memory");
#pragma unroll 1
  for (int i = first_item(n_hy); i < n_kv; i += g) item_kv(P, layer, i, smem);
  asm volatile("" ::: "memory");
#pragma unroll 1
  for (int i = first_item(n_hy + n_kv); i < n_q; i += g) item_q(P, layer, i, smem);
  asm volatile("" ::: "memory");
#pragma unroll 1
  for (int rep = 0; rep < 1 + PROBE_S5; ++rep)
#pragma unroll 1
  for (int i = first_item(n_hy + n_kv + n_q); i < n_s5; i += g) { item_s5_pass1(P, layer, i * 4 + (tidx() >> 6), smem); __syncthreads(); }
  asm volatile("" ::: "memory");
#pragma unroll 1
  for (int i = first_item(n_hy + n_kv + n_q + n_s5); i < n_hyc; i += g) item_hyena_ctx(P, layer, i, smem);
}
DI int crow32(int r, int hi) { return (r & 3) + 8 * (r >> 2) + 4 * hi; }
DI void item_attn(const Params& P, int bh, int q0, int key_lo, int ntiles, char* smem) {
  const int tid = tidx(), lane = tid & 63, wid = tid >> 6, r32 = lane & 31, hi = lane >> 5;
  const h16* Qb = reinterpret_cast<const h16*>(P.ws + OFF_Q) + (long)bh * KEYS * 96;
  const h16* Kb = reinterpret_cast<const h16*>(P.ws + OFF_K) + (long)bh * KEYS * 96;
  const h16* Vt = reinterpret_cast<const h16*>(P.ws + OFF_VT) + (long)bh * 64 * KEYS;
  h16x8 qf[6];
  { const h16* qrow = Qb + (long)(q0 + wid * 32 + r32) * 96 + hi * 8;
#pragma unroll
    for (int ds = 0; ds < 6; ++ds) qf[ds] = *reinterpret_cast<const h16x8*>(qrow + ds * 16); }
  constexpr int KT_BYTES = 64 * 208, VT_BYTES = 64 * 136, BUF = KT_BYTES + VT_BYTES;
  uint4 kr[3]; uint4 vr[2];
  const int vdv0 = tid >> 3, vpart = tid & 7;
  auto gload = [&](int j) {
    const long key0 = key_lo + j * 64;
#pragma unroll
    for (int i = 0; i < 3; ++i) kr[i] = *reinterpret_cast<const uint4*>(Kb + key0 * 96 + (long)(tid + 256 * i) * 8);
#pragma unroll
    for (int i = 0; i < 2; ++i) vr[i] = *reinterpret_cast<const uint4*>(Vt + (long)(vdv0 + 32 * i) * KEYS + key0 + vpart * 8);
  };
  auto swrite = [&](int buf) {
    char* ks = smem + buf * BUF; char* vs = ks + KT_BYTES;
#pragma unroll
    for (int i = 0; i < 3; ++i) { const int c = tid + 256 * i; *reinterpret_cast<uint4*>(ks + (c / 12) * 208 + (c % 12) * 16) = kr[i]; }
#pragma unroll
    for (int i = 0; i < 2; ++i) { char* d = vs + (vdv0 + 32 * i) * 136 + vpart * 16;
      *reinterpret_cast<uint2*>(d) = make_uint2(vr[i].x, vr[i].y); *reinterpret_cast<uint2*>(d + 8) = make_uint2(vr[i].z, vr[i].w); }
  };
  f32x16 o0, o1;
#pragma unroll
  for (int r = 0; r < 16; ++r) { o0[r] = 0.f; o1[r] = 0.f; }
  float m_run = -1e30f, l_run = 0.f;
  gload(0); swrite(0); __syncthreads();
  for (int j = 0; j < ntiles; ++j) {
    if (j + 1 < ntiles) gload(j + 1);
    const char* ks = smem + (j & 1) * BUF; const char* vs = ks + KT_BYTES;
    f32x16 p0, p1;
#pragma unroll
    for (int r = 0; r < 16; ++r) { p0[r] = 0.f; p1[r] = 0.f; }
#pragma unroll
    for (int ds = 0; ds < 6; ++ds) {
      const h16x8 a0 = *reinterpret_cast<const h16x8*>(ks + r32 * 208 + (ds * 16 + hi * 8) * 2);
      const h16x8 a1 = *reinterpret_cast<const h16x8*>(ks + (32 + r32) * 208 + (ds * 16 + hi * 8) * 2);
      p0 = __builtin_amdgcn_mfma_f32_32x32x16_f16(a0, qf[ds], p0, 0, 0, 0);
      p1 = __builtin_amdgcn_mfma_f32_32x32x16_f16(a1, qf[ds], p1, 0, 0, 0);
    }
    float mx = p0[0];
#pragma unroll
    for (int r = 1; r < 16; ++r) mx = fmaxf(mx, p0[r]);
#pragma unroll
    for (int r = 0; r < 16; ++r) mx = fmaxf(mx, p1[r]);
    mx = fmaxf(mx, __shfl_xor(mx, 32));
    const float mnew = fmaxf(m_run, mx);
    const float alpha = __builtin_amdgcn_exp2f(m_run - mnew);
    m_run = mnew;
    float rsum = 0.f;
#pragma unroll
    for (int r = 0; r < 16; ++r) { p0[r] = __builtin_amdgcn_exp2f(p0[r] - mnew); rsum += p0[r]; }
#pragma unroll
    for (int r = 0; r < 16; ++r) { p1[r] = __builtin_amdgcn_exp2f(p1[r] - mnew); rsum += p1[r]; }
    l_run = l_run * alpha + rsum;
#pragma unroll
    for (int r = 0; r < 16; ++r) { o0[r] *= alpha; o1[r] *= alpha; }
#pragma unroll
    for (int kb = 0; kb < 2; ++kb)
#pragma unroll
      for (int s = 0; s < 2; ++s) {
        h16x8 pf;
#pragma unroll
        for (int e = 0; e < 8; ++e) pf[e] = (h16)(kb ? p1[8 * s + e] : p0[8 * s + e]);
        const int koff = (32 * kb + 16 * s + 4 * hi) * 2;
        {
          const h16x4 lo = *reinterpret_cast<const h16x4*>(vs + r32 * 136 + koff), hh = *reinterpret_cast<const h16x4*>(vs + r32 * 136 + koff + 16);
          const h16x8 af = __builtin_shufflevector(lo, hh, 0, 1, 2, 3, 4, 5, 6, 7);
          o0 = __builtin_amdgcn_mfma_f32_32x32x16_f16(af, pf, o0, 0, 0, 0);
        }
        {
          const h16x4 lo = *reinterpret_cast<const h16x4*>(vs + (32 + r32) * 136 + koff), hh = *reinterpret_cast<const h16x4*>(vs + (32 + r32) * 136 + koff + 16);
          const h16x8 af = __builtin_shufflevector(lo, hh, 0, 1, 2, 3, 4, 5, 6, 7);
          o1 = __builtin_amdgcn_mfma_f32_32x32x16_f16(af, pf, o1, 0, 0, 0);
        }
      }
    if (j + 1 < ntiles) swrite((j + 1) & 1);
    __syncthreads();
  }
  const float lt = l_run + __shfl_xor(l_run, 32);
  const float inv = 1.f / lt;
  const int b = bh >> 3, hd = bh & 7; const int q = q0 + wid * 32 + r32;
  const long tok = q < SEQ ? (long)b * SEQ + q : (long)TLAT + b * CTXL + (q - SEQ);
  h16* yr = reinterpret_cast<h16*>(P.ws + OFF_YMLA) + tok * 512 + hd * 64;
#pragma unroll
  for (int g = 0; g < 4; ++g) {
    h16x4 a, c;
#pragma unroll
    for (int e = 0; e < 4; ++e) { a[e] = (h16)(o0[4 * g + e] * inv); c[e] = (h16)(o1[4 * g + e] * inv); }
    *reinterpret_cast<h16x4*>(yr + 8 * g + 4 * hi) = a;
    *reinterpret_cast<h16x4*>(yr + 32 + 8 * g + 4 * hi) = c;
  }
}
DI void item_s5_pass3(const Params& P, int layer, int b, int g, int ck, char* smem) {
  const int lane = tidx() & 63, wid = tidx() >> 6, fr = lane & 15, fq = lane >> 4;
  float* us = reinterpret_cast<float*>(smem + wid * 12800); char* Hs = smem + wid * 12800 + 4096;
  const int tokbase = ck < 4 ? TLAT + b * CTXL + ck * 64 : b * SEQ + (ck - 4) * 64;
  s5_stage_u(reinterpret_cast<const h16*>(P.ws + OFF_U), tokbase, g, us);
  __syncthreads();
  f32x4 yacc[4];
#pragma unroll
  for (int i = 0; i < 4; ++i) yacc[i] = f32x4{0.f, 0.f, 0.f, 0.f};
#pragma unroll
  for (int dir = 0; dir < 2; ++dir) {
    const long gi = (long)(layer * 2 + dir) * 24 + g;
    const float2 a = reinterpret_cast<const float2*>(P.ws + OFF_S5A)[gi * 64 + lane];
    const float2 a64 = reinterpret_cast<const float2*>(P.ws + OFF_S5A64)[gi * 64 + lane];
    const float2* Bb = reinterpret_cast<const float2*>(P.ws + OFF_S5B) + (gi * 64 + lane) * 16;
    float bre[16], bim[16];
#pragma unroll
    for (int c = 0; c < 16; ++c) { const float2 v = Bb[c]; bre[c] = v.x; bim[c] = v.y; }
    const int si = ck < 4 ? (dir ? 3 - ck : ck) : 4 + (dir ? 127 - (ck - 4) : ck - 4);
    const float2* Ep = reinterpret_cast<const float2*>(P.ws + OFF_E) + ((long)((b * 2 + dir) * 24 + g) * 132) * 64 + lane;
    float hr = 0.f, hi = 0.f;
#pragma unroll 16
    for (int i = 0; i < si; ++i) { const float2 e = Ep[(long)i * 64]; const float nr = a64.x * hr - a64.y * hi + e.x, ni = a64.x * hi + a64.y * hr + e.y; hr = nr; hi = ni; }
    const h16* Ct = reinterpret_cast<const h16*>(P.ws + OFF_S5C) + gi * 16 * 128 + fr * 128 + fq * 8;
    h16x8 cf[4];
#pragma unroll
    for (int ks = 0; ks < 4; ++ks) cf[ks] = *reinterpret_cast<const h16x8*>(Ct + ks * 32);
#pragma unroll
    for (int half = 0; half < 2; ++half) {
#pragma unroll 4
      for (int s = 0; s < 32; ++s) {
        const int step = half * 32 + s; const int tau = dir ? 63 - step : step;
        const float4* up = reinterpret_cast<const float4*>(us + tau * 16);
        float br = 0.f, bi = 0.f;
#pragma unroll
        for (int q = 0; q < 4; ++q) { const float4 u = up[q];
          br += bre[q * 4] * u.x + bre[q * 4 + 1] * u.y + bre[q * 4 + 2] * u.z + bre[q * 4 + 3] * u.w;
          bi += bim[q * 4] * u.x + bim[q * 4 + 1] * u.y + bim[q * 4 + 2] * u.z + bim[q * 4 + 3] * u.w; }
        const float nr = a.x * hr - a.y * hi + br, ni = a.x * hi + a.y * hr + bi; hr = nr; hi = ni;
        h16* hrow = reinterpret_cast<h16*>(Hs + (tau & 31) * 272);
        hrow[lane] = (h16)hr; hrow[64 + lane] = (h16)hi;
      }
      __syncthreads();
      const int tb = dir ? 1 - half : half;
#pragma unroll
      for (int sb2 = 0; sb2 < 2; ++sb2)
#pragma unroll
        for (int ks = 0; ks < 4; ++ks) {
          const h16x8 bf = *reinterpret_cast<const h16x8*>(Hs + (sb2 * 16 + fr) * 272 + (ks * 32 + fq * 8) * 2);
          yacc[tb * 2 + sb2] = __builtin_amdgcn_mfma_f32_16x16x32_f16(cf[ks], bf, yacc[tb * 2 + sb2], 0, 0, 0);
        }
      __syncthreads();
    }
  }
  const float* dsk = P.in[I_S5D] + layer * 384 + g * 16 + fq * 4;
  h16* Y = reinterpret_cast<h16*>(P.ws + OFF_YS5PRE);
#pragma unroll
  for (int sbi = 0; sbi < 4; ++sbi) {
    const int tl = sbi * 16 + fr; h16x4 o;
#pragma unroll
    for (int j = 0; j < 4; ++j) o[j] = (h16)geluf_(yacc[sbi][j] + dsk[j] * us[tl * 16 + fq * 4 + j]);
    *reinterpret_cast<h16x4*>(Y + (long)(tokbase + tl) * 384 + g * 16 + fq * 4) = o;
  }
  __syncthreads();
}
DI void phase_mix2(const Params& P, int layer, char* smem) {
  if ((gridDim.x & 7) == 0) {
    const int xcd = blockIdx.x & 7, li = blockIdx.x >> 3, nloc = gridDim.x >> 3;
    for (int k = li; k < 512; k += nloc) item_attn(P, xcd + 8 * (k >> 6), (k & 63) * 128, 0, KEYS / 64, smem);
  } else {
    for (int k = blockIdx.x; k < 4096; k += gridDim.x) item_attn(P, k >> 6, (k & 63) * 128, 0, KEYS / 64, smem);
  }
  const int n_actx = layer == 0 ? 128 : 0;
  const int nck = layer == 0 ? 132 : 128;
  const int n_s5 = NBATCH * 24 * nck / 4;
  for (int it = blockIdx.x; it < n_actx + n_s5; it += gridDim.x) {
    if (it < n_actx) { item_attn(P, it >> 1, SEQ + (it & 1) * 128, SEQ, CTXL / 64, smem); continue; }
    const int w = (it - n_actx) * 4 + (tidx() >> 6);
    const int ck = w % nck + (layer == 0 ? 0 : 4); const int r = w / nck;
    item_s5_pass3(P, layer, r / 24, r % 24, ck, smem);
  }
}
DI void phase_glu(const Params& P, int layer, char* smem) {
  const int tid = tidx(), lane = tid & 63, wid = tid >> 6, wr = wid >> 1, wc = wid & 1, fr = lane & 15, fq = lane >> 4;
  const h16* A = reinterpret_cast<const h16*>(P.ws + OFF_YS5PRE);
  const h16* W = reinterpret_cast<const h16*>(P.ws + OFF_WT) + (long)layer * WT_LAYER + WT_GLU;
  h16* Y = reinterpret_cast<h16*>(P.ws + OFF_YS5);
  const int MT = (layer == 0 ? TT : TLAT) / 128;
  const TileWalk tw = tw_init(MT, 6);
  for (int tile = tw.lb; tile < tw_count(tw); tile += tw.nlb) {
    int mt, nt; tw_decode(tw, tile, mt, nt);
    f32x4 acc[4][4]; acc_zero(acc);
    gemm_kloop(acc, A + (long)mt * 128 * 384, 384, 0, 128, W + (long)nt * 128 * 384, 384, 384, smem, opaque_tid());
#pragma unroll
    for (int m = 0; m < 4; ++m)
#pragma unroll
      for (int np = 0; np < 2; ++np)
#pragma unroll
        for (int j = 0; j < 4; ++j) {
          const int row = mt * 128 + wr * 64 + m * 16 + fq * 4 + j, col = nt * 64 + wc * 32 + np * 16 + fr;
          Y[(long)row * 384 + col] = (h16)(acc[m][2 * np][j] * sigmoidf_(acc[m][2 * np + 1][j]));
        }
  }
}
DI void phase_merge(const Params& P, int layer, char* smem) {
  const h16* H = reinterpret_cast<const h16*>(P.ws + OFF_H1);
  const h16* WL = reinterpret_cast<const h16*>(P.ws + OFF_WT) + (long)layer * WT_LAYER;
  h16* Mg = reinterpret_cast<h16*>(P.ws + OFF_MERGED);
  const int MT = (layer == 0 ? TT : TLAT) / 128;
  const TileWalk tw = tw_init(MT, 8);
  for (int tile = tw.lb; tile < tw_count(tw); tile += tw.nlb) {
    int mt, nt; tw_decode(tw, tile, mt, nt);
    h16* Tmp = reinterpret_cast<h16*>(P.ws + OFF_YS5PRE) + (long)blockIdx.x * 16384;
#pragma unroll 1
    for (int br = 0; br < 3; ++br) {
      const h16* Ab; const h16* Wb; int Kb;
      if (br == 0) { Ab = reinterpret_cast<const h16*>(P.ws + OFF_YHY) + (long)mt * 128 * 384; Wb = WL + WT_BRHY + (long)nt * 128 * 384; Kb = 384; }
      else if (br == 1) { Ab = reinterpret_cast<const h16*>(P.ws + OFF_YS5) + (long)mt * 128 * 384; Wb = WL + WT_BRS5 + (long)nt * 128 * 384; Kb = 384; }
      else { Ab = reinterpret_cast<const h16*>(P.ws + OFF_YMLA) + (long)mt * 128 * 512; Wb = WL + WT_BRMLA + (long)nt * 128 * 512; Kb = 512; }
      {
        f32x4 acc[4][4]; acc_zero(acc);
        gemm_kloop(acc, Ab, Kb, 0, 128, Wb, Kb, Kb, smem, opaque_tid());
        const int tid = tidx();
#pragma unroll
        for (int m = 0; m < 4; ++m)
#pragma unroll
          for (int n = 0; n < 4; ++n) {
            h16x4 o; o[0] = (h16)acc[m][n][0]; o[1] = (h16)acc[m][n][1]; o[2] = (h16)acc[m][n][2]; o[3] = (h16)acc[m][n][3];
            *reinterpret_cast<h16x4*>(Tmp + ((m * 4 + n) * 256 + tid) * 4) = o;
          }
      }
      f32x4 acc[4][4]; acc_zero(acc);
      gemm_kloop(acc, H + (long)mt * 128 * 1024, 1024, 0, 128, WL + WT_WGATE + (long)(br * 1024 + nt * 128) * 1024, 1024, 1024, smem, opaque_tid());
      const int tid = tidx(), lane = tid & 63, wid = tid >> 6, wr = wid >> 1, wc = wid & 1, fr = lane & 15, fq = lane >> 4;
#pragma unroll
      for (int m = 0; m < 4; ++m)
#pragma unroll
        for (int n = 0; n < 4; ++n) {
          const h16x4 bv = *reinterpret_cast<const h16x4*>(Tmp + ((m * 4 + n) * 256 + tid) * 4);
#pragma unroll
          for (int j = 0; j < 4; ++j) {
            h16* dst = Mg + (long)(mt * 128 + wr * 64 + m * 16 + fq * 4 + j) * 1024 + nt * 128 + wc * 64 + n * 16 + fr;
            const float prev = br == 0 ? 0.f : (float)*dst;
            *dst = (h16)(prev + sigmoidf_(acc[m][n][j]) * (float)bv[j]);
          }
          __builtin_amdgcn_sched_barrier(0);
        }
    }
  }
}
DI void phase_resid(const Params& P, int layer, int stage_src, size_t a_off, int K, long w_off, int gate_idx, char* smem) {
  const int tid = tidx(), lane = tid & 63, wid = tid >> 6, wr = wid >> 1, wc = wid & 1, fr = lane & 15, fq = lane >> 4;
  const h16* A = reinterpret_cast<const h16*>(P.ws + a_off);
  const h16* W = reinterpret_cast<const h16*>(P.ws + OFF_WT) + (long)layer * WT_LAYER + w_off;
  const float* mod = reinterpret_cast<const float*>(P.ws + OFF_MOD) + (long)layer * 9 * 6144 + gate_idx * 1024;
  const int MT = (layer == 0 ? TT : TLAT) / 128;
  const TileWalk tw = tw_init(MT, 8);
  for (int tile = tw.lb; tile < tw_count(tw); tile += tw.nlb) {
    int mt, nt; tw_decode(tw, tile, mt, nt);
    f32x4 acc[4][4]; acc_zero(acc);
    gemm_kloop(acc, A + (long)mt * 128 * K, K, 0, 128, W + (long)nt * 128 * K, K, K, smem, opaque_tid());
    const Tok tk = tokinfo(mt * 128);
    const float* gp = mod + tk.mrow * 6144 + nt * 128 + wc * 64 + fr;
#pragma unroll
    for (int m = 0; m < 4; ++m)
#pragma unroll
      for (int j = 0; j < 4; ++j) {
        const int t = mt * 128 + wr * 64 + m * 16 + fq * 4 + j;
        const float* xs = xrow_src(P, stage_src, t) + nt * 128 + wc * 64 + fr; float* xd = xrow_dst(P, t) + nt * 128 + wc * 64 + fr;
#pragma unroll
        for (int n = 0; n < 4; ++n) xd[n * 16] = xs[n * 16] + gp[n * 16] * acc[m][n][j];
      }
  }
}
DI void phase_ffn_up(const Params& P, int layer, char* smem) {
  const int tid = tidx(), lane = tid & 63, wid = tid >> 6, wr = wid >> 1, wc = wid & 1, fr = lane & 15, fq = lane >> 4;
  const h16* H = reinterpret_cast<const h16*>(P.ws + OFF_H2);
  const h16* W = reinterpret_cast<const h16*>(P.ws + OFF_WT) + (long)layer * WT_LAYER + WT_UP;
  h16* F = reinterpret_cast<h16*>(P.ws + OFF_F);
  const float* cw = P.in[I_FCW] + (long)layer * 3 * 5632; const float* cb = P.in[I_FCB] + (long)layer * 5632;
  float* Zs = reinterpret_cast<float*>(smem);
  const int n_mt = 8 * 66 + (layer == 0 ? 8 * 3 : 0);
  const TileWalk tw = tw_init(n_mt, 44);
  for (int tile = tw.lb; tile < tw_count(tw); tile += tw.nlb) {
    int mi, nt; tw_decode(tw, tile, mi, nt);
    int seq0, Ls, ti;
    if (mi < 528) { seq0 = (mi / 66) * SEQ; Ls = SEQ; ti = mi % 66; } else { const int u = mi - 528; seq0 = TLAT + (u / 3) * CTXL; Ls = CTXL; ti = u % 3; }
    const int p0 = ti * 126 - 1;
    const int a_lo = ti == 0 ? 1 : 0, a_hi = min(128, Ls - p0);
    const int nout = min(126, Ls - ti * 126);
    f32x4 acc[4][4]; acc_zero(acc);
    gemm_kloop(acc, H + ((long)seq0 + p0) * 1024, 1024, a_lo, a_hi, W + (long)nt * 128 * 1024, 1024, 1024, smem, opaque_tid());
#pragma unroll
    for (int m = 0; m < 4; ++m)
#pragma unroll
      for (int n = 0; n < 4; ++n)
#pragma unroll
        for (int j = 0; j < 4; ++j) Zs[(wr * 64 + m * 16 + fq * 4 + j) * 132 + wc * 64 + n * 16 + fr] = acc[m][n][j];
    __syncthreads();
    {
      const int jc = tid & 63, rg = tid >> 6;
      const int ucol = (jc >> 5) * 64 + ((jc >> 4) & 1) * 32 + (jc & 15), gcol = ucol + 16;
      const int cu = nt * 64 + jc, cg = 2816 + cu;
      const float wu0 = cw[cu], wu1 = cw[5632 + cu], wu2 = cw[2 * 5632 + cu], bu = cb[cu];
      const float wg0 = cw[cg], wg1 = cw[5632 + cg], wg2 = cw[2 * 5632 + cg], bg = cb[cg];
      for (int r = 1 + rg; r <= nout; r += 4) {
        const float au = wu0 * Zs[(r - 1) * 132 + ucol] + wu1 * Zs[r * 132 + ucol] + wu2 * Zs[(r + 1) * 132 + ucol] + bu;
        const float ag = wg0 * Zs[(r - 1) * 132 + gcol] + wg1 * Zs[r * 132 + gcol] + wg2 * Zs[(r + 1) * 132 + gcol] + bg;
        F[((long)seq0 + p0 + r) * 2816 + cu] = (h16)(siluf_(au) * ag);
      }
    }
    __syncthreads();
  }
}
DI void phase_norm2(const Params& P, int layer) { normmod_rows(P, layer, 1, 1, layer == 0 ? TT : TLAT, blockIdx.x, gridDim.x); }

constexpr int N_PHASES = 22;
#ifndef PROBE_REPEAT
#define PROBE_REPEAT 0u
#endif
template <int PH> DI void run_phase_t(const Params& P, char* smem) {
  asm volatile("" ::: "memory");
  if constexpr (PH == 0) phase_prologue(P, smem);
  else if constexpr (PH == 21) phase_final(P);
  else {
    constexpr int layer = (PH - 1) / 10, s = (PH - 1) % 10;
    if constexpr (s == 0) phase_norm1(P, layer, smem);
    else if constexpr (s == 1) phase_gemm_in(P, layer, smem);
    else if constexpr (s == 2) phase_mix1(P, layer, smem);
    else if constexpr (s == 3) phase_mix2(P, layer, smem);
    else if constexpr (s == 4) phase_glu(P, layer, smem);
    else if constexpr (s == 5) phase_merge(P, layer, smem);
    else if constexpr (s == 6) phase_resid(P, layer, layer, OFF_MERGED, 1024, WT_WO, 2, smem);
    else if constexpr (s == 7) phase_norm2(P, layer);
    else if constexpr (s == 8) phase_ffn_up(P, layer, smem);
    else phase_resid(P, layer, 1, OFF_F, 2816, WT_DOWN, 5, smem);
  }
}
DI void run_phase(const Params& P, int ph, char* smem) {
  switch (ph) {
#define RP(i) case i: run_phase_t<i>(P, smem); break;
    RP(0) RP(1) RP(2) RP(3) RP(4) RP(5) RP(6) RP(7) RP(8) RP(9) RP(10) RP(11) RP(12) RP(13) RP(14) RP(15) RP(16) RP(17) RP(18) RP(19) RP(20) RP(21)
#undef RP
    default: break;
  }
}
#ifndef MULTI_LAUNCH
#define MULTI_LAUNCH 0
#endif
__global__ void __launch_bounds__(NTHREADS, 2) fwd_megakernel(Params P) {
  extern __shared__ __attribute__((aligned(16))) char smem[];
  cg::grid_group grid = cg::this_grid();
#define RP(i) run_phase_t<i>(P, smem); grid.sync(); if constexpr ((PROBE_REPEAT >> i) & 1) { run_phase_t<i>(P, smem); grid.sync(); }
  RP(0) RP(1) RP(2) RP(3) RP(4) RP(5) RP(6) RP(7) RP(8) RP(9) RP(10) RP(11) RP(12) RP(13) RP(14) RP(15) RP(16) RP(17) RP(18) RP(19) RP(20)
#undef RP
  run_phase_t<21>(P, smem);
}
#if MULTI_LAUNCH
__global__ void __launch_bounds__(NTHREADS, 2) fwd_phase_kernel(Params P, int ph) {
  extern __shared__ __attribute__((aligned(16))) char smem[];
  run_phase(P, ph, smem);
}
#endif

extern "C" void kernel_launch(void* const* d_in, const int* in_sizes, int n_in, void* d_out, int out_size, void* d_ws, size_t ws_size,
                              hipStream_t stream) {
  static int grid_blocks = 0;
  if (!grid_blocks) {
    int dev = 0, cus = 0, per_cu = 0;
    (void)hipGetDevice(&dev);
    (void)hipDeviceGetAttribute(&cus, hipDeviceAttributeMultiprocessorCount, dev);
    (void)hipFuncSetAttribute((const void*)fwd_megakernel, hipFuncAttributeMaxDynamicSharedMemorySize, SMEM_BYTES);
#if MULTI_LAUNCH
    (void)hipFuncSetAttribute((const void*)fwd_phase_kernel, hipFuncAttributeMaxDynamicSharedMemorySize, SMEM_BYTES);
#endif
    (void)hipOccupancyMaxActiveBlocksPerMultiprocessor(&per_cu, fwd_megakernel, NTHREADS, SMEM_BYTES);
    if (per_cu > 2) per_cu = 2;
    if (per_cu < 1) per_cu = 1;
    grid_blocks = cus * per_cu;
    if (ws_size < OFF_END) fprintf(stderr, "workspace too small: %zu < %zu\n", ws_size, (size_t)OFF_END);
  }
  Params p{};
  for (int i = 0; i < 41; ++i) p.in[i] = (const float*)d_in[i];
  p.out = (float*)d_out; p.ws = (char*)d_ws; p.pad_ = 0;
#if MULTI_LAUNCH
  for (int ph = 0; ph < N_PHASES; ++ph) hipLaunchKernelGGL(fwd_phase_kernel, dim3(grid_blocks), dim3(NTHREADS), SMEM_BYTES, stream, p, ph);
#else
  void* args[] = {&p};
  hipError_t e = hipLaunchCooperativeKernel((void*)fwd_megakernel, dim3(grid_blocks), dim3(NTHREADS), args, SMEM_BYTES, stream);
  if (e != hipSuccess) fprintf(stderr, "cooperative launch failed: %s (grid %d)\n", hipGetErrorString(e), grid_blocks);
#endif
}
```

Measured before the change: 20.18 ms.

## Pad GEMM leading dims, XOR-swizzle LDS, stage epilogues, and cheapen FFT twiddles

```diff
diff --git a/kernel.hip b/kernel.hip
--- a/kernel.hip
+++ b/kernel.hip
@@ -16,14 +16,15 @@
 constexpr float EPS = 1e-6f;
 constexpr float QSCALE = 0.10206207261596575f * 1.4426950408889634f;
 
-constexpr long WT_WIN = 0, WT_WGATE = WT_WIN + 2432L * 1024, WT_UKV = WT_WGATE + 3072L * 1024, WT_UQ = WT_UKV + 1024L * 256,
+constexpr int LD1 = 1088, LD2 = 2880;
+constexpr long WT_WIN = 0, WT_WGATE = WT_WIN + 2432L * LD1, WT_UKV = WT_WGATE + 3072L * LD1, WT_UQ = WT_UKV + 1024L * 256,
                WT_GLU = WT_UQ + 1024L * 512, WT_BRHY = WT_GLU + 768L * 384, WT_BRS5 = WT_BRHY + 1024L * 384,
-               WT_BRMLA = WT_BRS5 + 1024L * 384, WT_WO = WT_BRMLA + 1024L * 512, WT_UP = WT_WO + 1024L * 1024,
-               WT_DOWN = WT_UP + 5632L * 1024, WT_LAYER = WT_DOWN + 1024L * 2816;
+               WT_BRMLA = WT_BRS5 + 1024L * 384, WT_WO = WT_BRMLA + 1024L * 512, WT_UP = WT_WO + 1024L * LD1,
+               WT_DOWN = WT_UP + 5632L * LD1, WT_LAYER = WT_DOWN + 1024L * LD2;
 constexpr size_t al256(size_t x) { return (x + 255) / 256 * 256; }
 constexpr size_t OFF_WT = 0;
 constexpr size_t OFF_H1 = al256(OFF_WT + 2 * WT_LAYER * 2);
-constexpr size_t OFF_U = al256(OFF_H1 + (size_t)TT * 1024 * 2);
+constexpr size_t OFF_U = al256(OFF_H1 + (size_t)TT * LD1 * 2);
 constexpr size_t OFF_KVLAT = al256(OFF_U + (size_t)TT * 384 * 2);
 constexpr size_t OFF_QLAT = al256(OFF_KVLAT + (size_t)TT * 256 * 2);
 constexpr size_t OFF_PHY = al256(OFF_QLAT + (size_t)TT * 512 * 2);
@@ -48,8 +49,8 @@
 constexpr size_t OFF_END = al256(OFF_ROPE + (size_t)SEQ * 16 * 8);
 constexpr size_t OFF_YS5 = OFF_U, OFF_YMLA = OFF_QLAT, OFF_MERGED = OFF_Q, OFF_F = OFF_U, OFF_H2 = OFF_H1;
 static_assert(OFF_END <= (size_t)1024 * 1024 * 1024, "workspace over 1 GiB");
-static_assert(OFF_F + (size_t)TT * 2816 * 2 <= OFF_FILT, "f alias overruns");
-static_assert(OFF_MERGED + (size_t)TT * 1024 * 2 <= OFF_VT, "merged alias overruns");
+static_assert(OFF_F + (size_t)TT * LD2 * 2 <= OFF_FILT, "f alias overruns");
+static_assert(OFF_MERGED + (size_t)TT * LD1 * 2 <= OFF_VT, "merged alias overruns");
 
 constexpr int SMEM_BYTES = 73728 + 2048;
 
@@ -83,55 +84,95 @@
 DI Tok tokinfo(int t) { Tok k; if (t < TLAT) { k.b = t >> 13; k.pos = t & 8191; k.ctx = 0; k.mrow = k.b; } else { int u = t - TLAT; k.b = u >> 8; k.pos = u & 255; k.ctx = 1; k.mrow = 8; } return k; }
 
 struct Stg { uint4 a0, a1, a2, a3, b0, b1, b2, b3; };
-DI uint4 ld_or_zero(const h16* p, bool ok) { uint4 v = make_uint4(0, 0, 0, 0); if (ok) v = *reinterpret_cast<const uint4*>(p); return v; }
-DI void g_load(Stg& s, const h16* __restrict__ Ap, const h16* __restrict__ Bp, long a32, long b32, int k0, int srow, int a_lo, int a_hi) {
-  s.a0 = ld_or_zero(Ap + k0, srow >= a_lo && srow < a_hi);
-  s.a1 = ld_or_zero(Ap + a32 + k0, srow + 32 >= a_lo && srow + 32 < a_hi);
-  s.a2 = ld_or_zero(Ap + 2 * a32 + k0, srow + 64 >= a_lo && srow + 64 < a_hi);
-  s.a3 = ld_or_zero(Ap + 3 * a32 + k0, srow + 96 >= a_lo && srow + 96 < a_hi);
+DI void g_load(Stg& s, const h16* __restrict__ A0, const h16* __restrict__ A1, const h16* __restrict__ A2, const h16* __restrict__ A3,
+               const h16* __restrict__ Bp, long b32, int k0) {
+  s.a0 = *reinterpret_cast<const uint4*>(A0 + k0); s.a1 = *reinterpret_cast<const uint4*>(A1 + k0);
+  s.a2 = *reinterpret_cast<const uint4*>(A2 + k0); s.a3 = *reinterpret_cast<const uint4*>(A3 + k0);
   s.b0 = *reinterpret_cast<const uint4*>(Bp + k0); s.b1 = *reinterpret_cast<const uint4*>(Bp + b32 + k0);
   s.b2 = *reinterpret_cast<const uint4*>(Bp + 2 * b32 + k0); s.b3 = *reinterpret_cast<const uint4*>(Bp + 3 * b32 + k0);
 }
-DI void s_write(char* sw, const Stg& s) {
-  *reinterpret_cast<uint4*>(sw) = s.a0; *reinterpret_cast<uint4*>(sw + 32 * 144) = s.a1; *reinterpret_cast<uint4*>(sw + 64 * 144) = s.a2; *reinterpret_cast<uint4*>(sw + 96 * 144) = s.a3;
-  *reinterpret_cast<uint4*>(sw + 18432) = s.b0; *reinterpret_cast<uint4*>(sw + 18432 + 32 * 144) = s.b1; *reinterpret_cast<uint4*>(sw + 18432 + 64 * 144) = s.b2; *reinterpret_cast<uint4*>(sw + 18432 + 96 * 144) = s.b3;
-}
-DI void mma_step(f32x4 (&acc)[4][4], const char* sra, const char* srb) {
+DI uint4 zsel(uint4 v, bool ok) { return ok ? v : make_uint4(0, 0, 0, 0); }
+DI void s_write(char* sw, const Stg& s, int okm) {
+  *reinterpret_cast<uint4*>(sw) = zsel(s.a0, okm & 1); *reinterpret_cast<uint4*>(sw + 32 * 128) = zsel(s.a1, okm & 2);
+  *reinterpret_cast<uint4*>(sw + 64 * 128) = zsel(s.a2, okm & 4); *reinterpret_cast<uint4*>(sw + 96 * 128) = zsel(s.a3, okm & 8);
+  *reinterpret_cast<uint4*>(sw + 16384) = s.b0; *reinterpret_cast<uint4*>(sw + 16384 + 32 * 128) = s.b1; *reinterpret_cast<uint4*>(sw + 16384 + 64 * 128) = s.b2; *reinterpret_cast<uint4*>(sw + 16384 + 96 * 128) = s.b3;
+}
+#ifndef PROBE_MFMA
+#define PROBE_MFMA 0
+#endif
+#if PROBE_MFMA
+DI void mma_step(f32x4 (&acc)[4][4], const char* sa, const char* sb, int o0, int o1, f32x4 (&dmy)[2][4]) {
+#else
+DI void mma_step(f32x4 (&acc)[4][4], const char* sa, const char* sb, int o0, int o1) {
+#endif
 #pragma unroll
   for (int ks = 0; ks < 2; ++ks) {
     h16x8 af[4], bf[4];
-#pragma unroll
-    for (int m = 0; m < 4; ++m) af[m] = *reinterpret_cast<const h16x8*>(sra + m * 16 * 144 + ks * 64);
-#pragma unroll
-    for (int n = 0; n < 4; ++n) bf[n] = *reinterpret_cast<const h16x8*>(srb + n * 16 * 144 + ks * 64);
+    const int o = ks ? o1 : o0;
+#pragma unroll
+    for (int m = 0; m < 4; ++m) af[m] = *reinterpret_cast<const h16x8*>(sa + m * 16 * 128 + o);
+#pragma unroll
+    for (int n = 0; n < 4; ++n) bf[n] = *reinterpret_cast<const h16x8*>(sb + n * 16 * 128 + o);
 #pragma unroll
     for (int m = 0; m < 4; ++m)
 #pragma unroll
       for (int n = 0; n < 4; ++n) acc[m][n] = __builtin_amdgcn_mfma_f32_16x16x32_f16(af[m], bf[n], acc[m][n], 0, 0, 0);
+#if PROBE_MFMA
+#pragma unroll
+    for (int m = 0; m < 2; ++m)
+#pragma unroll
+      for (int n = 0; n < 4; ++n) dmy[m][n] = __builtin_amdgcn_mfma_f32_16x16x32_f16(af[m + 2], bf[n], dmy[m][n], 0, 0, 0);
+#endif
   }
 }
 DI void gemm_kloop(f32x4 (&acc)[4][4], const h16* __restrict__ A, long lda, int a_lo, int a_hi,
                    const h16* __restrict__ Bt, long ldb, int K, char* smem, int tid) {
   const int lane = tid & 63, wid = tid >> 6, wr = wid >> 1, wc = wid & 1, fr = lane & 15, fq = lane >> 4;
+#if PROBE_MFMA
+  f32x4 dmy[2][4];
+  for (int m = 0; m < 2; ++m) for (int n = 0; n < 4; ++n) dmy[m][n] = f32x4{0.f, 0.f, 0.f, 0.f};
+#define MMA(a, b, c, d, e) mma_step(a, b, c, d, e, dmy)
+#else
+#define MMA(a, b, c, d, e) mma_step(a, b, c, d, e)
+#endif
   Stg s0, s1;
   const int srow = tid >> 3, skc = tid & 7;
-  const h16* Ap = A + (long)srow * lda + skc * 8; const h16* Bp = Bt + (long)srow * ldb + skc * 8;
-  const long a32 = 32 * lda, b32 = 32 * ldb;
-  char* sw = smem + srow * 144 + skc * 16;
-  const char* sra = smem + (wr * 64 + fr) * 144 + fq * 16; const char* srb = smem + 18432 + (wc * 64 + fr) * 144 + fq * 16;
+  int okm = 0;
+  const h16* Ar[4];
+#pragma unroll
+  for (int i = 0; i < 4; ++i) { const int row = srow + 32 * i; const bool ok = row >= a_lo && row < a_hi; okm |= ok ? (1 << i) : 0;
+    const int rc = min(max(row, a_lo), a_hi - 1); Ar[i] = A + (long)rc * lda + skc * 8; }
+  const h16* Bp = Bt + (long)srow * ldb + skc * 8;
+  const long b32 = 32 * ldb;
+  char* sw = smem + srow * 128 + ((skc ^ ((srow >> 1) & 7)) << 4);
+  const char* sra = smem + (wr * 64 + fr) * 128; const char* srb = smem + 16384 + (wc * 64 + fr) * 128;
+  const int o0 = (fq ^ ((fr >> 1) & 7)) << 4, o1 = ((4 + fq) ^ ((fr >> 1) & 7)) << 4;
   const int nk = K >> 6;
-  g_load(s0, Ap, Bp, a32, b32, 0, srow, a_lo, a_hi); g_load(s1, Ap, Bp, a32, b32, 64, srow, a_lo, a_hi);
-  s_write(sw, s0); __syncthreads();
-  for (int kt = 0; kt < nk; kt += 2) {
-    if (kt + 2 < nk) g_load(s0, Ap, Bp, a32, b32, (kt + 2) << 6, srow, a_lo, a_hi);
-    mma_step(acc, sra, srb);
-    s_write(sw + 36864, s1);
-    __syncthreads();
-    if (kt + 3 < nk) g_load(s1, Ap, Bp, a32, b32, (kt + 3) << 6, srow, a_lo, a_hi);
-    mma_step(acc, sra + 36864, srb + 36864);
-    if (kt + 2 < nk) s_write(sw, s0);
-    __syncthreads();
-  }
+  g_load(s0, Ar[0], Ar[1], Ar[2], Ar[3], Bp, b32, 0); g_load(s1, Ar[0], Ar[1], Ar[2], Ar[3], Bp, b32, 64);
+  s_write(sw, s0, okm); __syncthreads();
+  for (int kt = 0; kt + 2 < nk; kt += 2) {
+    g_load(s0, Ar[0], Ar[1], Ar[2], Ar[3], Bp, b32, (kt + 2) << 6);
+    __builtin_amdgcn_sched_barrier(0);
+    MMA(acc, sra, srb, o0, o1);
+    __builtin_amdgcn_sched_barrier(0);
+    s_write(sw + 32768, s1, okm);
+    __syncthreads();
+    g_load(s1, Ar[0], Ar[1], Ar[2], Ar[3], Bp, b32, (kt + 3) << 6);
+    __builtin_amdgcn_sched_barrier(0);
+    MMA(acc, sra + 32768, srb + 32768, o0, o1);
+    __builtin_amdgcn_sched_barrier(0);
+    s_write(sw, s0, okm);
+    __syncthreads();
+  }
+  MMA(acc, sra, srb, o0, o1);
+  s_write(sw + 32768, s1, okm);
+  __syncthreads();
+  MMA(acc, sra + 32768, srb + 32768, o0, o1);
+  __syncthreads();
+#if PROBE_MFMA
+  { float z = 0.f; asm volatile("" : "+v"(z)); for (int m = 0; m < 2; ++m) for (int n = 0; n < 4; ++n) acc[m][n] += dmy[m][n] * z; }
+#endif
+#undef MMA
 }
 struct TileWalk { int lb, nlb, m0, Mx, NT, nfull; };
 DI TileWalk tw_init(int MT, int NT) { TileWalk w; w.lb = blockIdx.x >> 3; w.nlb = gridDim.x >> 3; w.Mx = MT >> 3; w.m0 = (blockIdx.x & 7) * w.Mx; w.NT = NT; w.nfull = (w.Mx >> 3) * 8 * NT; return w; }
@@ -139,6 +180,34 @@
 DI void tw_decode(const TileWalk& w, int idx, int& mt, int& nt) {
   if (idx < w.nfull) { const int mg = idx / (8 * w.NT), r = idx % (8 * w.NT); nt = r >> 3; mt = w.m0 + mg * 8 + (r & 7); }
   else { const int rem = w.Mx & 7, r = idx - w.nfull; nt = r / rem; mt = w.m0 + (w.Mx & ~7) + r % rem; }
+}
+DI void stage_acc(const f32x4 (&acc)[4][4], float* Zs, int tid) {
+  const int lane = tid & 63, wid = tid >> 6, wr = wid >> 1, wc = wid & 1, fr = lane & 15, fq = lane >> 4;
+#pragma unroll
+  for (int m = 0; m < 4; ++m)
+#pragma unroll
+    for (int n = 0; n < 4; ++n)
+#pragma unroll
+      for (int j = 0; j < 4; ++j) Zs[(wr * 64 + m * 16 + fq * 4 + j) * 132 + wc * 64 + n * 16 + fr] = acc[m][n][j];
+  __syncthreads();
+}
+DI void stage_acc_t(const f32x4 (&acc)[4][4], float* Zs, int tid) {
+  const int lane = tid & 63, wid = tid >> 6, wr = wid >> 1, wc = wid & 1, fr = lane & 15, fq = lane >> 4;
+#pragma unroll
+  for (int m = 0; m < 4; ++m)
+#pragma unroll
+    for (int n = 0; n < 4; ++n)
+      *reinterpret_cast<float4*>(Zs + (wc * 64 + n * 16 + fr) * 132 + wr * 64 + m * 16 + fq * 4) = make_float4(acc[m][n][0], acc[m][n][1], acc[m][n][2], acc[m][n][3]);
+  __syncthreads();
+}
+DI void copy_out_f16(const float* Zs, h16* __restrict__ dst, long row0, long ld, int cb, int tid) {
+#pragma unroll
+  for (int it = 0; it < 8; ++it) {
+    const int chunk = it * 256 + tid, row = chunk >> 4, c8 = (chunk & 15) * 8;
+    const float4 x0 = *reinterpret_cast<const float4*>(Zs + row * 132 + c8), x1 = *reinterpret_cast<const float4*>(Zs + row * 132 + c8 + 4);
+    h16x8 o; o[0] = (h16)x0.x; o[1] = (h16)x0.y; o[2] = (h16)x0.z; o[3] = (h16)x0.w; o[4] = (h16)x1.x; o[5] = (h16)x1.y; o[6] = (h16)x1.z; o[7] = (h16)x1.w;
+    *reinterpret_cast<h16x8*>(dst + (row0 + row) * ld + cb + c8) = o;
+  }
 }
 DI void acc_zero(f32x4 (&acc)[4][4]) {
 #pragma unroll
@@ -169,9 +238,10 @@
     default: return n;
   }
 }
-struct MatDesc { const float* src; const float* scale; long dst; int K, Nmy, Nsrc; };
+struct MatDesc { const float* src; const float* scale; long dst; int K, Nmy, Nsrc, ld; };
 DI MatDesc get_mat(const Params& P, int layer, int mat) {
   MatDesc d; d.scale = nullptr;
+  d.ld = (mat == 0 || mat == 1 || mat == 8 || mat == 9) ? LD1 : 0;
   switch (mat) {
     case 0: d.src = P.in[I_WIN] + (long)layer * 1024 * 5408; d.dst = WT_WIN; d.K = 1024; d.Nmy = 2432; d.Nsrc = 5408; break;
     case 1: d.src = P.in[I_WIN] + (long)layer * 1024 * 5408; d.dst = WT_WGATE; d.K = 1024; d.Nmy = 3072; d.Nsrc = 5408; break;
@@ -183,8 +253,9 @@
     case 7: d.src = P.in[I_WBRMLA] + (long)layer * 512 * 1024; d.dst = WT_BRMLA; d.K = 512; d.Nmy = 1024; d.Nsrc = 1024; break;
     case 8: d.src = P.in[I_WO] + (long)layer * 1024 * 1024; d.dst = WT_WO; d.K = 1024; d.Nmy = 1024; d.Nsrc = 1024; break;
     case 9: d.src = P.in[I_WUP] + (long)layer * 1024 * 5632; d.dst = WT_UP; d.K = 1024; d.Nmy = 5632; d.Nsrc = 5632; break;
-    default: d.src = P.in[I_WDOWN] + (long)layer * 2816 * 1024; d.dst = WT_DOWN; d.K = 2816; d.Nmy = 1024; d.Nsrc = 1024; break;
-  }
+    default: d.src = P.in[I_WDOWN] + (long)layer * 2816 * 1024; d.dst = WT_DOWN; d.K = 2816; d.Nmy = 1024; d.Nsrc = 1024; d.ld = LD2; break;
+  }
+  if (d.ld == 0) d.ld = d.K;
   return d;
 }
 constexpr int WT_TILES_PER_LAYER = 608 + 768 + 64 + 128 + 72 + 96 + 96 + 128 + 256 + 1408 + 704;
@@ -205,7 +276,7 @@
   __syncthreads();
   const float s = d.scale ? d.scale[k0 + lx] : 1.f;
 #pragma unroll 4
-  for (int i = 0; i < 16; ++i) { int nn = i * 4 + ly; dst[(long)(n0 + nn) * d.K + k0 + lx] = (h16)(tile[lx * 65 + nn] * s); }
+  for (int i = 0; i < 16; ++i) { int nn = i * 4 + ly; dst[(long)(n0 + nn) * d.ld + k0 + lx] = (h16)(tile[lx * 65 + nn] * s); }
   __syncthreads();
 }
 DI void item_mod(const Params& P, int item, char* smem) {
@@ -341,7 +412,7 @@
       h16x4 o;
       o[0] = (h16)(v[i].x * r * gg.x * (1.f + s1.x) + s0.x); o[1] = (h16)(v[i].y * r * gg.y * (1.f + s1.y) + s0.y);
       o[2] = (h16)(v[i].z * r * gg.z * (1.f + s1.z) + s0.z); o[3] = (h16)(v[i].w * r * gg.w * (1.f + s1.w) + s0.w);
-      *reinterpret_cast<h16x4*>(H + (long)t * 1024 + c) = o;
+      *reinterpret_cast<h16x4*>(H + (long)t * LD1 + c) = o;
     }
   }
 }
@@ -362,6 +433,12 @@
     }
   }
 }
+DI float2 r8(int idx) { const float c = 0.70710678118654752f; return idx == 0 ? make_float2(1.f, 0.f) : idx == 1 ? make_float2(c, -c) : idx == 2 ? make_float2(0.f, -1.f) : make_float2(-c, -c); }
+DI float2 cmul_r8(float2 w, int idx, bool cj) {
+  if (idx == 0) return w;
+  float2 r = r8(idx); if (cj) r.y = -r.y;
+  return cmul(w, r);
+}
 template <int S> DI void fft_dif_pass(float2* X, int h) {
   const int hs = h >> (S - 1);
 #pragma unroll 1
@@ -370,16 +447,21 @@
     float2 v[1 << S];
 #pragma unroll
     for (int k = 0; k < (1 << S); ++k) v[k] = X[i0 + k * hs];
+    float2 wp[S];
+    wp[0] = twid(-(float)j / (float)(2 * h));
+#pragma unroll
+    for (int q = 1; q < S; ++q) wp[q] = cmul(wp[q - 1], wp[q - 1]);
 #pragma unroll
     for (int q = 0; q < S; ++q) {
-      const int hq = h >> q, dist = 1 << (S - 1 - q);
+      const int dist = 1 << (S - 1 - q);
 #pragma unroll
       for (int k = 0; k < (1 << S); ++k) {
         if (k & dist) continue;
         const float2 a = v[k], b = v[k + dist];
-        const int e = j + (k & (dist - 1)) * hs;
+        const int m = k & (dist - 1);
+        const float2 tw = cmul_r8(wp[q], m << (3 - (S - q)), false);
         v[k] = make_float2(a.x + b.x, a.y + b.y);
-        v[k + dist] = cmul(make_float2(a.x - b.x, a.y - b.y), twid(-(float)e / (float)(2 * hq)));
+        v[k + dist] = cmul(make_float2(a.x - b.x, a.y - b.y), tw);
       }
     }
 #pragma unroll
@@ -395,14 +477,19 @@
     float2 v[1 << S];
 #pragma unroll
     for (int k = 0; k < (1 << S); ++k) v[k] = X[i0 + k * hs];
+    float2 bp[S];
+    bp[S - 1] = twid((float)j / (float)(2 * hmax));
+#pragma unroll
+    for (int q = S - 2; q >= 0; --q) bp[q] = cmul(bp[q + 1], bp[q + 1]);
 #pragma unroll
     for (int q = 0; q < S; ++q) {
-      const int hq = hs << q, dist = 1 << q;
+      const int dist = 1 << q;
 #pragma unroll
       for (int k = 0; k < (1 << S); ++k) {
         if (k & dist) continue;
-        const int e = j + (k & (dist - 1)) * hs;
-        const float2 a = v[k], b = cmul(v[k + dist], twid((float)e / (float)(2 * hq)));
+        const int m = k & (dist - 1);
+        const float2 tw = cmul_r8(bp[q], m << (3 - (q + 1)), true);
+        const float2 a = v[k], b = cmul(v[k + dist], tw);
         v[k] = make_float2(a.x + b.x, a.y + b.y);
         v[k + dist] = make_float2(a.x - b.x, a.y - b.y);
       }
@@ -502,27 +589,22 @@
   for (int tile = tw.lb; tile < tw_count(tw); tile += tw.nlb) {
     int mt, nt; tw_decode(tw, tile, mt, nt);
     f32x4 acc[4][4]; acc_zero(acc);
-    gemm_kloop(acc, H + (long)mt * 128 * 1024, 1024, 0, 128, W + (long)nt * 128 * 1024, 1024, 1024, smem, opaque_tid());
+    gemm_kloop(acc, H + (long)mt * 128 * LD1, LD1, 0, 128, W + (long)nt * 128 * LD1, LD1, 1024, smem, opaque_tid());
     const int t0 = mt * 128; const Tok tk = tokinfo(t0);
-    if (nt < 9) {
-      h16* dst; int ld, cb;
-      if (nt < 3) { dst = U; ld = 384; cb = nt * 128; } else if (nt < 5) { dst = KV; ld = 256; cb = (nt - 3) * 128; } else { dst = QL; ld = 512; cb = (nt - 5) * 128; }
-#pragma unroll
-      for (int m = 0; m < 4; ++m)
-#pragma unroll
-        for (int n = 0; n < 4; ++n)
-#pragma unroll
-          for (int j = 0; j < 4; ++j) dst[(long)(t0 + wr * 64 + m * 16 + fq * 4 + j) * ld + cb + wc * 64 + n * 16 + fr] = (h16)acc[m][n][j];
-    } else if (nt < 18) {
-      h16* base = tk.ctx ? PHYC + (long)tk.b * 1152 * CTXL : PHY + (long)tk.b * 1152 * SEQ; const int lp = tk.ctx ? CTXL : SEQ;
-#pragma unroll
-      for (int m = 0; m < 4; ++m)
-#pragma unroll
-        for (int n = 0; n < 4; ++n) {
-          const int ch = (nt - 9) * 128 + wc * 64 + n * 16 + fr; const int pos = tk.pos + wr * 64 + m * 16 + fq * 4;
-          h16x4 o; o[0] = (h16)acc[m][n][0]; o[1] = (h16)acc[m][n][1]; o[2] = (h16)acc[m][n][2]; o[3] = (h16)acc[m][n][3];
-          *reinterpret_cast<h16x4*>(base + (long)ch * lp + pos) = o;
-        }
+    if (nt < 18) {
+      float* Zs = reinterpret_cast<float*>(smem);
+      const int t2 = tidx();
+      if (nt < 9) {
+        stage_acc(acc, Zs, t2);
+        h16* dst; int ld, cb;
+        if (nt < 3) { dst = U; ld = 384; cb = nt * 128; } else if (nt < 5) { dst = KV; ld = 256; cb = (nt - 3) * 128; } else { dst = QL; ld = 512; cb = (nt - 5) * 128; }
+        copy_out_f16(Zs, dst, t0, ld, cb, t2);
+      } else {
+        stage_acc_t(acc, Zs, t2);
+        h16* base = tk.ctx ? PHYC + (long)tk.b * 1152 * CTXL : PHY + (long)tk.b * 1152 * SEQ; const int lp = tk.ctx ? CTXL : SEQ;
+        copy_out_f16(Zs, base, (nt - 9) * 128, lp, tk.pos, t2);
+      }
+      __syncthreads();
     } else if (wc == 0) {
 #pragma unroll
       for (int m = 0; m < 4; ++m)
@@ -990,7 +1072,7 @@
           }
       }
       f32x4 acc[4][4]; acc_zero(acc);
-      gemm_kloop(acc, H + (long)mt * 128 * 1024, 1024, 0, 128, WL + WT_WGATE + (long)(br * 1024 + nt * 128) * 1024, 1024, 1024, smem, opaque_tid());
+      gemm_kloop(acc, H + (long)mt * 128 * LD1, LD1, 0, 128, WL + WT_WGATE + (long)(br * 1024 + nt * 128) * LD1, LD1, 1024, smem, opaque_tid());
       const int tid = tidx(), lane = tid & 63, wid = tid >> 6, wr = wid >> 1, wc = wid & 1, fr = lane & 15, fq = lane >> 4;
 #pragma unroll
       for (int m = 0; m < 4; ++m)
@@ -999,7 +1081,7 @@
           const h16x4 bv = *reinterpret_cast<const h16x4*>(Tmp + ((m * 4 + n) * 256 + tid) * 4);
 #pragma unroll
           for (int j = 0; j < 4; ++j) {
-            h16* dst = Mg + (long)(mt * 128 + wr * 64 + m * 16 + fq * 4 + j) * 1024 + nt * 128 + wc * 64 + n * 16 + fr;
+            h16* dst = Mg + (long)(mt * 128 + wr * 64 + m * 16 + fq * 4 + j) * LD1 + nt * 128 + wc * 64 + n * 16 + fr;
             const float prev = br == 0 ? 0.f : (float)*dst;
             *dst = (h16)(prev + sigmoidf_(acc[m][n][j]) * (float)bv[j]);
           }
@@ -1018,18 +1100,22 @@
   for (int tile = tw.lb; tile < tw_count(tw); tile += tw.nlb) {
     int mt, nt; tw_decode(tw, tile, mt, nt);
     f32x4 acc[4][4]; acc_zero(acc);
-    gemm_kloop(acc, A + (long)mt * 128 * K, K, 0, 128, W + (long)nt * 128 * K, K, K, smem, opaque_tid());
+    const int ld = K == 1024 ? LD1 : LD2;
+    gemm_kloop(acc, A + (long)mt * 128 * ld, ld, 0, 128, W + (long)nt * 128 * ld, ld, K, smem, opaque_tid());
     const Tok tk = tokinfo(mt * 128);
-    const float* gp = mod + tk.mrow * 6144 + nt * 128 + wc * 64 + fr;
-#pragma unroll
-    for (int m = 0; m < 4; ++m)
-#pragma unroll
-      for (int j = 0; j < 4; ++j) {
-        const int t = mt * 128 + wr * 64 + m * 16 + fq * 4 + j;
-        const float* xs = xrow_src(P, stage_src, t) + nt * 128 + wc * 64 + fr; float* xd = xrow_dst(P, t) + nt * 128 + wc * 64 + fr;
-#pragma unroll
-        for (int n = 0; n < 4; ++n) xd[n * 16] = xs[n * 16] + gp[n * 16] * acc[m][n][j];
-      }
+    float* Zs = reinterpret_cast<float*>(smem);
+    const int t2 = tidx();
+    stage_acc(acc, Zs, t2);
+    const int c4 = (t2 & 31) * 4;
+    const float4 g4 = *reinterpret_cast<const float4*>(mod + tk.mrow * 6144 + nt * 128 + c4);
+#pragma unroll 4
+    for (int it = 0; it < 16; ++it) {
+      const int row = it * 8 + (t2 >> 5); const int t = mt * 128 + row;
+      const float4 a4 = *reinterpret_cast<const float4*>(Zs + row * 132 + c4);
+      const float4 x4 = *reinterpret_cast<const float4*>(xrow_src(P, stage_src, t) + nt * 128 + c4);
+      *reinterpret_cast<float4*>(xrow_dst(P, t) + nt * 128 + c4) = make_float4(x4.x + g4.x * a4.x, x4.y + g4.y * a4.y, x4.z + g4.z * a4.z, x4.w + g4.w * a4.w);
+    }
+    __syncthreads();
   }
 }
 DI void phase_ffn_up(const Params& P, int layer, char* smem) {
@@ -1049,7 +1135,7 @@
     const int a_lo = ti == 0 ? 1 : 0, a_hi = min(128, Ls - p0);
     const int nout = min(126, Ls - ti * 126);
     f32x4 acc[4][4]; acc_zero(acc);
-    gemm_kloop(acc, H + ((long)seq0 + p0) * 1024, 1024, a_lo, a_hi, W + (long)nt * 128 * 1024, 1024, 1024, smem, opaque_tid());
+    gemm_kloop(acc, H + ((long)seq0 + p0) * LD1, LD1, a_lo, a_hi, W + (long)nt * 128 * LD1, LD1, 1024, smem, opaque_tid());
 #pragma unroll
     for (int m = 0; m < 4; ++m)
 #pragma unroll
@@ -1066,7 +1152,7 @@
       for (int r = 1 + rg; r <= nout; r += 4) {
         const float au = wu0 * Zs[(r - 1) * 132 + ucol] + wu1 * Zs[r * 132 + ucol] + wu2 * Zs[(r + 1) * 132 + ucol] + bu;
         const float ag = wg0 * Zs[(r - 1) * 132 + gcol] + wg1 * Zs[r * 132 + gcol] + wg2 * Zs[(r + 1) * 132 + gcol] + bg;
-        F[((long)seq0 + p0 + r) * 2816 + cu] = (h16)(siluf_(au) * ag);
+        F[((long)seq0 + p0 + r) * LD2 + cu] = (h16)(siluf_(au) * ag);
       }
     }
     __syncthreads();
@@ -1136,6 +1222,9 @@
     (void)hipOccupancyMaxActiveBlocksPerMultiprocessor(&per_cu, fwd_megakernel, NTHREADS, SMEM_BYTES);
     if (per_cu > 2) per_cu = 2;
     if (per_cu < 1) per_cu = 1;
+#ifdef PROBE_FORCE2
+    per_cu = 2;
+#endif
     grid_blocks = cus * per_cu;
     if (ws_size < OFF_END) fprintf(stderr, "workspace too small: %zu < %zu\n", ws_size, (size_t)OFF_END);
   }
```

Result: faster. 19.71 ms (-2.3%).
